# Kernel optimization log

Hardware: AMD Instinct MI355X
Metric: run time of the kernel (lower is better)

The kernel has to match this reference:

```python
"""One inference step of a hybrid streaming encoder: 4 interleaved layers. Layer i uses token mixer
(i mod 4): 0 = S5 diagonal complex state-space + GLU, 1 = differential attention, 2 = multi-head latent
attention, 3 = chunked spatial-gating MLP. Every layer is followed by a squared-ReLU MLP. Each sub-layer
uses pre-RMSNorm with adaLN shift / scale / gate from a per-sequence conditioning vector. A final RMSNorm
is applied. Softmax mixers use a block-causal mask over chunks of CHUNK = 64 frames.

Inputs:
  x_prompt (BATCH, SEQ, D_MODEL), x_sample (DEC_BATCH, DEC_SEQ, D_MODEL)
  c_prompt (BATCH, D_MODEL), c_sample (DEC_BATCH, D_MODEL)
  state_s5_re / state_s5_im (DEC_BATCH, S5_GROUPS, S5_STATE)
  cache_diff_k / cache_diff_v (DEC_BATCH, PAST_LEN, DIFF_HEADS, 2*DIFF_DH)   (K stored after rotary)
  cache_mla_ckv (DEC_BATCH, PAST_LEN, MLA_KV_RANK), cache_mla_krope (DEC_BATCH, PAST_LEN, MLA_ROPE)
  then the weights.

Output tuple:
  0  y_prompt (BATCH, SEQ, D_MODEL)
  1  y_sample (DEC_BATCH, DEC_SEQ, D_MODEL)
  2,3  S5 final state re / im, prompt (BATCH, S5_GROUPS, S5_STATE)
  4,5  S5 updated state re / im, sample (DEC_BATCH, S5_GROUPS, S5_STATE)
  6,7  diff-attn K / V rows, prompt (BATCH, SEQ, DIFF_HEADS, 2*DIFF_DH)
  8,9  diff-attn K / V rows, sample (DEC_BATCH, DEC_SEQ, DIFF_HEADS, 2*DIFF_DH)
  10,11  MLA latent / rotary-key rows, prompt (BATCH, SEQ, MLA_KV_RANK), (BATCH, SEQ, MLA_ROPE)
  12,13  MLA latent / rotary-key rows, sample (DEC_BATCH, DEC_SEQ, MLA_KV_RANK), (DEC_BATCH, DEC_SEQ, MLA_ROPE)
  14  spatial-gating v rows opening a new 128-chunk, sample (DEC_BATCH, DEC_SEQ, SGU_WIDTH)
"""
import math
import jax
import jax.numpy as jnp
from jax import lax

D_MODEL = 1024
BATCH = 4
SEQ = 8192
DEPTH = 4
DEC_BATCH = 16
DEC_SEQ = 64
PAST_LEN = 4096

CHUNK = 64
N_MIXERS = 4
Q_BLOCK = 128
NORM_EPS = 1e-6
ROPE_THETA = 10000.0
NEG_INF = -1e30
D_FF = 4 * D_MODEL

S5_GROUP = 16
S5_GROUPS = D_MODEL // S5_GROUP
S5_STATE = 64
S5_SCAN_BLOCK = 128
S5_DT_MIN = 1e-3
S5_DT_MAX = 1e-1

DIFF_HEADS = 8
DIFF_DH = D_MODEL // (2 * DIFF_HEADS)
DIFF_LAYER = 1
LAMBDA_INIT = 0.8 - 0.6 * math.exp(-0.3 * DIFF_LAYER)

MLA_HEADS = 16
MLA_Q_RANK = 256
MLA_KV_RANK = 128
MLA_NOPE = 64
MLA_ROPE = 32
MLA_V = 64
MLA_SCALE = (MLA_NOPE + MLA_ROPE) ** -0.5

SGU_CHUNK = 128
SGU_WIDTH = 2 * D_MODEL
SGU_GROUPS = 8
SGU_GDIM = SGU_WIDTH // SGU_GROUPS


def rmsnorm(x, g):
    xf = x.astype(jnp.float32)
    y = xf * lax.rsqrt(jnp.mean(xf * xf, axis=-1, keepdims=True) + NORM_EPS)
    return (y * g.astype(jnp.float32)).astype(x.dtype)


def modulate(x, g, shift, scale):
    return rmsnorm(x, g) * (1.0 + scale[:, None, :]) + shift[:, None, :]


def rope(x, pos):
    half = x.shape[-1] // 2
    inv_freq = ROPE_THETA ** (-jnp.arange(half, dtype=jnp.float32) / half)
    ang = pos.astype(jnp.float32)[:, None] * inv_freq[None, :]
    cos = jnp.cos(ang)[:, None, :]
    sin = jnp.sin(ang)[:, None, :]
    xf = x.astype(jnp.float32)
    x1, x2 = xf[..., :half], xf[..., half:]
    return jnp.concatenate([x1 * cos - x2 * sin, x1 * sin + x2 * cos], axis=-1).astype(x.dtype)


def block_causal_sweep(fn, q_parts, seq_len):
    nb = seq_len // Q_BLOCK
    key_chunk = jnp.arange(seq_len) // CHUNK

    def to_blocks(a):
        return jnp.moveaxis(a.reshape((a.shape[0], nb, Q_BLOCK) + a.shape[2:]), 1, 0)

    def body(args):
        j, qs = args
        q_chunk = (j * Q_BLOCK + jnp.arange(Q_BLOCK)) // CHUNK
        mask = key_chunk[None, :] <= q_chunk[:, None]
        return fn(qs, mask)

    out = lax.map(body, (jnp.arange(nb), tuple(to_blocks(a) for a in q_parts)))
    out = jnp.moveaxis(out, 0, 1)
    return out.reshape((out.shape[0], seq_len) + out.shape[3:])


def _lin_combine(e1, e2):
    a1, b1 = e1
    a2, b2 = e2
    return a1 * a2, a2 * b1 + b2


def s5_mixer(h, h0_re, h0_im, a_re, a_im, b_re, b_im, c_re, c_im, d, log_dt, w_glu_a, w_glu_b):
    B, L, _ = h.shape
    f32 = jnp.float32
    lam = lax.complex(a_re.astype(f32), a_im.astype(f32))
    dt = jnp.exp(log_dt.astype(f32))[:, None]
    a_bar = jnp.exp(lam * dt)
    b_bar = ((a_bar - 1.0) / lam)[..., None] * lax.complex(b_re.astype(f32), b_im.astype(f32))
    c_mat = lax.complex(c_re.astype(f32), c_im.astype(f32))
    u = h.astype(f32).reshape(B, L, S5_GROUPS, S5_GROUP)
    if h0_re is None:
        h0 = jnp.zeros((B, S5_GROUPS, S5_STATE), jnp.complex64)
    else:
        h0 = lax.complex(h0_re.astype(f32), h0_im.astype(f32))
    T = S5_SCAN_BLOCK if L % S5_SCAN_BLOCK == 0 else L
    ub = jnp.moveaxis(u.reshape(B, L // T, T, S5_GROUPS, S5_GROUP), 1, 0)

    def block(hc, u_blk):
        bu = jnp.einsum('gpc,btgc->btgp', b_bar, u_blk.astype(jnp.complex64))
        bu = bu.at[:, 0].add(a_bar * hc)
        a = jnp.broadcast_to(a_bar, bu.shape)
        _, hs = lax.associative_scan(_lin_combine, (a, bu), axis=1)
        y = jnp.real(jnp.einsum('gcp,btgp->btgc', c_mat, hs))
        return hs[:, -1], y

    h_last, ys = lax.scan(block, h0, ub)
    y = jnp.moveaxis(ys, 0, 1).reshape(B, L, D_MODEL) + d.astype(f32) * h.astype(f32)
    z = jax.nn.gelu(y).astype(h.dtype)
    out = (z @ w_glu_a) * jax.nn.sigmoid(z @ w_glu_b)
    return out, jnp.real(h_last).astype(h.dtype), jnp.imag(h_last).astype(h.dtype)


def diff_core(q, k, v, lam, mask):
    s = jnp.einsum('bqhcd,bkhcd->bhcqk', q, k, preferred_element_type=jnp.float32) * (DIFF_DH ** -0.5)
    if mask is not None:
        s = jnp.where(mask, s, NEG_INF)
    p = jax.nn.softmax(s, axis=-1)
    a = p[:, :, 0] - lam * p[:, :, 1]
    return jnp.einsum('bhqk,bkhe->bqhe', a, v).astype(v.dtype)


def diff_attn_mixer(h, pos, cache_k, cache_v, w_qkv, lq1, lk1, lq2, lk2, g_sub, w_o):
    B, L, _ = h.shape
    q, k, v = jnp.split(h @ w_qkv, 3, axis=-1)
    q = rope(q.reshape(B, L, 2 * DIFF_HEADS, DIFF_DH), pos).reshape(B, L, DIFF_HEADS, 2, DIFF_DH)
    k = rope(k.reshape(B, L, 2 * DIFF_HEADS, DIFF_DH), pos).reshape(B, L, DIFF_HEADS, 2, DIFF_DH)
    v = v.reshape(B, L, DIFF_HEADS, 2 * DIFF_DH)
    f32 = jnp.float32
    lam = (jnp.exp(jnp.sum(lq1.astype(f32) * lk1.astype(f32)))
           - jnp.exp(jnp.sum(lq2.astype(f32) * lk2.astype(f32))) + LAMBDA_INIT)
    if cache_k is None:
        o = block_causal_sweep(lambda qs, m: diff_core(qs[0], k, v, lam, m), (q,), L)
    else:
        P = cache_k.shape[1]
        k_all = jnp.concatenate([cache_k.reshape(B, P, DIFF_HEADS, 2, DIFF_DH), k], axis=1)
        v_all = jnp.concatenate([cache_v, v], axis=1)
        o = diff_core(q, k_all, v_all, lam, None)
    o = rmsnorm(o, g_sub) * (1.0 - LAMBDA_INIT)
    out = o.reshape(B, L, D_MODEL) @ w_o
    return out, k.reshape(B, L, DIFF_HEADS, 2 * DIFF_DH), v


def mla_core(q_nope, q_rope, k_nope, k_rope, v, mask):
    s = (jnp.einsum('bqhn,bkhn->bhqk', q_nope, k_nope, preferred_element_type=jnp.float32)
         + jnp.einsum('bqhe,bke->bhqk', q_rope, k_rope, preferred_element_type=jnp.float32)) * MLA_SCALE
    if mask is not None:
        s = jnp.where(mask, s, NEG_INF)
    p = jax.nn.softmax(s, axis=-1)
    return jnp.einsum('bhqk,bkhv->bqhv', p, v).astype(v.dtype)


def mla_mixer(h, pos, cache_ckv, cache_krope, w_dq, g_q, w_uq, w_dkv, g_kv, w_uk, w_uv, w_o):
    B, L, _ = h.shape
    q = (rmsnorm(h @ w_dq, g_q) @ w_uq).reshape(B, L, MLA_HEADS, MLA_NOPE + MLA_ROPE)
    q_nope = q[..., :MLA_NOPE]
    q_rope = rope(q[..., MLA_NOPE:], pos)
    kv = h @ w_dkv
    ckv = rmsnorm(kv[..., :MLA_KV_RANK], g_kv)
    krope = rope(kv[..., None, MLA_KV_RANK:], pos)[:, :, 0]
    if cache_ckv is None:
        ckv_all, krope_all = ckv, krope
    else:
        ckv_all = jnp.concatenate([cache_ckv, ckv], axis=1)
        krope_all = jnp.concatenate([cache_krope, krope], axis=1)
    k_nope = jnp.einsum('bkr,rhn->bkhn', ckv_all, w_uk)
    v = jnp.einsum('bkr,rhv->bkhv', ckv_all, w_uv)
    if cache_ckv is None:
        o = block_causal_sweep(lambda qs, m: mla_core(qs[0], qs[1], k_nope, krope_all, v, m),
                               (q_nope, q_rope), L)
    else:
        o = mla_core(q_nope, q_rope, k_nope, krope_all, v, None)
    out = o.reshape(B, L, MLA_HEADS * MLA_V) @ w_o
    return out, ckv, krope


def sgu_mixer(h, w_in, g_v, w_s, b_s, w_out):
    B, L, _ = h.shape
    u, v = jnp.split(jax.nn.gelu(h @ w_in), 2, axis=-1)
    v = rmsnorm(v, g_v)
    T = min(L, SGU_CHUNK)
    vb = v.reshape(B, L // T, T, SGU_GROUPS, SGU_GDIM)
    w = jnp.tril(w_s[:, :T, :T])
    sv = jnp.einsum('gts,bnsgd->bntgd', w, vb) + b_s[:, :T].T[:, :, None]
    out = (u * sv.reshape(B, L, SGU_WIDTH)) @ w_out
    return out, v


def sq_relu_mlp(h, w_up, w_down):
    return jnp.square(jax.nn.relu(h @ w_up)) @ w_down


def run_trunk(x, c, pos, past, p):
    new = {}
    cond = jax.nn.silu(c)
    for i in range(DEPTH):
        mod = cond @ p['w_ada'][i] + p['b_ada'][i]
        sh1, sc1, gt1, sh2, sc2, gt2 = jnp.split(mod, 6, axis=-1)
        h = modulate(x, p['g_mix'][i], sh1, sc1)
        kind = i % N_MIXERS
        if kind == 0:
            h0_re = None if past is None else past['s5_re']
            h0_im = None if past is None else past['s5_im']
            out, new['s5_re'], new['s5_im'] = s5_mixer(
                h, h0_re, h0_im, p['s5_a_re'], p['s5_a_im'], p['s5_b_re'], p['s5_b_im'],
                p['s5_c_re'], p['s5_c_im'], p['s5_d'], p['s5_log_dt'], p['s5_w_glu_a'], p['s5_w_glu_b'])
        elif kind == 1:
            ck = None if past is None else past['diff_k']
            cv = None if past is None else past['diff_v']
            out, new['diff_k'], new['diff_v'] = diff_attn_mixer(
                h, pos, ck, cv, p['diff_w_qkv'], p['diff_lambda_q1'], p['diff_lambda_k1'],
                p['diff_lambda_q2'], p['diff_lambda_k2'], p['diff_g_sub'], p['diff_w_o'])
        elif kind == 2:
            cc = None if past is None else past['mla_ckv']
            cr = None if past is None else past['mla_krope']
            out, new['mla_ckv'], new['mla_krope'] = mla_mixer(
                h, pos, cc, cr, p['mla_w_dq'], p['mla_g_q'], p['mla_w_uq'], p['mla_w_dkv'],
                p['mla_g_kv'], p['mla_w_uk'], p['mla_w_uv'], p['mla_w_o'])
        else:
            out, new['sgu_v'] = sgu_mixer(h, p['sgu_w_in'], p['sgu_g_v'], p['sgu_w_s'],
                                          p['sgu_b_s'], p['sgu_w_out'])
        x = x + (1.0 + gt1)[:, None, :] * out
        h = modulate(x, p['g_ffn'][i], sh2, sc2)
        x = x + (1.0 + gt2)[:, None, :] * sq_relu_mlp(h, p['w_up'][i], p['w_down'][i])
    return rmsnorm(x, p['g_final']), new


def setup_inputs(seed: int = 0) -> dict:
    key = jax.random.key(seed)
    keys = list(jax.random.split(key, 64))
    f32 = jnp.float32
    counter = [0]

    def nxt():
        k = keys[counter[0]]
        counter[0] += 1
        return k

    def nrm(shape, scale=1.0):
        return jax.random.normal(nxt(), shape, f32) * scale

    D = D_MODEL
    G, P, C = S5_GROUPS, S5_STATE, S5_GROUP
    n_idx = jnp.arange(P, dtype=f32)[None, :]
    out = {}
    out['x_prompt'] = nrm((BATCH, SEQ, D))
    out['x_sample'] = nrm((DEC_BATCH, DEC_SEQ, D))
    out['c_prompt'] = nrm((BATCH, D))
    out['c_sample'] = nrm((DEC_BATCH, D))
    out['state_s5_re'] = nrm((DEC_BATCH, G, P), 0.3)
    out['state_s5_im'] = nrm((DEC_BATCH, G, P), 0.3)
    out['cache_diff_k'] = nrm((DEC_BATCH, PAST_LEN, DIFF_HEADS, 2 * DIFF_DH))
    out['cache_diff_v'] = nrm((DEC_BATCH, PAST_LEN, DIFF_HEADS, 2 * DIFF_DH))
    out['cache_mla_ckv'] = nrm((DEC_BATCH, PAST_LEN, MLA_KV_RANK))
    out['cache_mla_krope'] = nrm((DEC_BATCH, PAST_LEN, MLA_ROPE))
    out['w_ada'] = nrm((DEPTH, D, 6 * D), 0.1 * D ** -0.5)
    out['b_ada'] = nrm((DEPTH, 6 * D), 0.01)
    out['g_mix'] = 1.0 + nrm((DEPTH, D), 0.05)
    out['g_ffn'] = 1.0 + nrm((DEPTH, D), 0.05)
    out['w_up'] = nrm((DEPTH, D, D_FF), D ** -0.5)
    out['w_down'] = nrm((DEPTH, D_FF, D), D_FF ** -0.5)
    out['g_final'] = 1.0 + nrm((D,), 0.05)
    out['s5_a_re'] = -0.5 + nrm((G, P), 0.01)
    out['s5_a_im'] = math.pi * n_idx + nrm((G, P), 0.01)
    out['s5_b_re'] = nrm((G, P, C), (2 * C) ** -0.5)
    out['s5_b_im'] = nrm((G, P, C), (2 * C) ** -0.5)
    out['s5_c_re'] = nrm((G, C, P), (2 * P) ** -0.5)
    out['s5_c_im'] = nrm((G, C, P), (2 * P) ** -0.5)
    out['s5_d'] = nrm((D,))
    out['s5_log_dt'] = jax.random.uniform(nxt(), (G,), f32, math.log(S5_DT_MIN), math.log(S5_DT_MAX))
    out['s5_w_glu_a'] = nrm((D, D), D ** -0.5)
    out['s5_w_glu_b'] = nrm((D, D), D ** -0.5)
    out['diff_w_qkv'] = nrm((D, 3 * D), D ** -0.5)
    out['diff_lambda_q1'] = nrm((DIFF_DH,), 0.1)
    out['diff_lambda_k1'] = nrm((DIFF_DH,), 0.1)
    out['diff_lambda_q2'] = nrm((DIFF_DH,), 0.1)
    out['diff_lambda_k2'] = nrm((DIFF_DH,), 0.1)
    out['diff_g_sub'] = 1.0 + nrm((2 * DIFF_DH,), 0.05)
    out['diff_w_o'] = nrm((D, D), D ** -0.5)
    out['mla_w_dq'] = nrm((D, MLA_Q_RANK), D ** -0.5)
    out['mla_g_q'] = 1.0 + nrm((MLA_Q_RANK,), 0.05)
    out['mla_w_uq'] = nrm((MLA_Q_RANK, MLA_HEADS * (MLA_NOPE + MLA_ROPE)), MLA_Q_RANK ** -0.5)
    out['mla_w_dkv'] = nrm((D, MLA_KV_RANK + MLA_ROPE), D ** -0.5)
    out['mla_g_kv'] = 1.0 + nrm((MLA_KV_RANK,), 0.05)
    out['mla_w_uk'] = nrm((MLA_KV_RANK, MLA_HEADS, MLA_NOPE), MLA_KV_RANK ** -0.5)
    out['mla_w_uv'] = nrm((MLA_KV_RANK, MLA_HEADS, MLA_V), MLA_KV_RANK ** -0.5)
    out['mla_w_o'] = nrm((MLA_HEADS * MLA_V, D), (MLA_HEADS * MLA_V) ** -0.5)
    out['sgu_w_in'] = nrm((D, 2 * SGU_WIDTH), D ** -0.5)
    out['sgu_g_v'] = 1.0 + nrm((SGU_WIDTH,), 0.05)
    out['sgu_w_s'] = nrm((SGU_GROUPS, SGU_CHUNK, SGU_CHUNK), SGU_CHUNK ** -0.5)
    out['sgu_b_s'] = 1.0 + nrm((SGU_GROUPS, SGU_CHUNK), 0.05)
    out['sgu_w_out'] = nrm((SGU_WIDTH, D), SGU_WIDTH ** -0.5)
    return out


def reference(x_prompt, x_sample, c_prompt, c_sample, state_s5_re, state_s5_im,
              cache_diff_k, cache_diff_v, cache_mla_ckv, cache_mla_krope,
              w_ada, b_ada, g_mix, g_ffn, w_up, w_down, g_final,
              s5_a_re, s5_a_im, s5_b_re, s5_b_im, s5_c_re, s5_c_im, s5_d, s5_log_dt,
              s5_w_glu_a, s5_w_glu_b,
              diff_w_qkv, diff_lambda_q1, diff_lambda_k1, diff_lambda_q2, diff_lambda_k2,
              diff_g_sub, diff_w_o,
              mla_w_dq, mla_g_q, mla_w_uq, mla_w_dkv, mla_g_kv, mla_w_uk, mla_w_uv, mla_w_o,
              sgu_w_in, sgu_g_v, sgu_w_s, sgu_b_s, sgu_w_out):
    params = {
        'w_ada': w_ada, 'b_ada': b_ada, 'g_mix': g_mix, 'g_ffn': g_ffn,
        'w_up': w_up, 'w_down': w_down, 'g_final': g_final,
        's5_a_re': s5_a_re, 's5_a_im': s5_a_im, 's5_b_re': s5_b_re, 's5_b_im': s5_b_im,
        's5_c_re': s5_c_re, 's5_c_im': s5_c_im, 's5_d': s5_d, 's5_log_dt': s5_log_dt,
        's5_w_glu_a': s5_w_glu_a, 's5_w_glu_b': s5_w_glu_b,
        'diff_w_qkv': diff_w_qkv, 'diff_lambda_q1': diff_lambda_q1, 'diff_lambda_k1': diff_lambda_k1,
        'diff_lambda_q2': diff_lambda_q2, 'diff_lambda_k2': diff_lambda_k2,
        'diff_g_sub': diff_g_sub, 'diff_w_o': diff_w_o,
        'mla_w_dq': mla_w_dq, 'mla_g_q': mla_g_q, 'mla_w_uq': mla_w_uq, 'mla_w_dkv': mla_w_dkv,
        'mla_g_kv': mla_g_kv, 'mla_w_uk': mla_w_uk, 'mla_w_uv': mla_w_uv, 'mla_w_o': mla_w_o,
        'sgu_w_in': sgu_w_in, 'sgu_g_v': sgu_g_v, 'sgu_w_s': sgu_w_s, 'sgu_b_s': sgu_b_s,
        'sgu_w_out': sgu_w_out,
    }
    past = {
        's5_re': state_s5_re, 's5_im': state_s5_im,
        'diff_k': cache_diff_k, 'diff_v': cache_diff_v,
        'mla_ckv': cache_mla_ckv, 'mla_krope': cache_mla_krope,
    }
    pos_p = jnp.arange(x_prompt.shape[1], dtype=jnp.int32)
    pos_s = cache_diff_k.shape[1] + jnp.arange(x_sample.shape[1], dtype=jnp.int32)
    y_prompt, sp = run_trunk(x_prompt, c_prompt, pos_p, None, params)
    y_sample, ss = run_trunk(x_sample, c_sample, pos_s, past, params)
    return (y_prompt, y_sample,
            sp['s5_re'], sp['s5_im'], ss['s5_re'], ss['s5_im'],
            sp['diff_k'], sp['diff_v'], ss['diff_k'], ss['diff_v'],
            sp['mla_ckv'], sp['mla_krope'], ss['mla_ckv'], ss['mla_krope'],
            ss['sgu_v'])
```

## Files before the change

kernel.hip:

```cpp
#include <hip/hip_runtime.h>
#include <hip/hip_cooperative_groups.h>
#include <stdint.h>
#include <stdio.h>
namespace cg = cooperative_groups;

#ifndef MK_SINGLE
#define MK_SINGLE 1
#endif

typedef unsigned short bf16_t;
typedef __attribute__((ext_vector_type(8))) short bf16x8;
typedef __attribute__((ext_vector_type(4))) short s16x4;
typedef __attribute__((ext_vector_type(4))) unsigned u32x4;
typedef __attribute__((ext_vector_type(16))) float f32x16;
typedef __bf16 bf2_t __attribute__((ext_vector_type(2)));
typedef float fl2_t __attribute__((ext_vector_type(2)));
#define DI __device__ __forceinline__
#define MFMA(a, b, c) __builtin_amdgcn_mfma_f32_32x32x16_bf16((a), (b), (c), 0, 0, 0)

constexpr int NTP = 32768, NTS = 1024, NT = 33792;
constexpr int SLK = 4160;
constexpr int KROWS = 99328;
constexpr float NORM_EPS = 1e-6f;
constexpr float LAMBDA_INIT = 0.35550906759096933f;
constexpr float L2E = 1.4426950408889634f;

constexpr size_t O_S5RP = (size_t)NT * 1024, O_S5IP = O_S5RP + 16384, O_S5RS = O_S5IP + 16384, O_S5IS = O_S5RS + 65536,
                 O_DKP = O_S5IS + 65536, O_DVP = O_DKP + (size_t)NTP * 1024, O_DKS = O_DVP + (size_t)NTP * 1024,
                 O_DVS = O_DKS + (size_t)NTS * 1024, O_CKP = O_DVS + (size_t)NTS * 1024, O_KRP = O_CKP + (size_t)NTP * 128,
                 O_CKS = O_KRP + (size_t)NTP * 32, O_KRS = O_CKS + (size_t)NTS * 128, O_SGV = O_KRS + (size_t)NTS * 32;

constexpr size_t W_CTRL = 0;
constexpr size_t W_LAM = 16384;
constexpr size_t W_MODP = W_LAM + 256;
constexpr size_t W_MOD = W_MODP + 8ull * 20 * 24576 * 4;
constexpr size_t W_AP = W_MOD + 20ull * 24576 * 4;
constexpr size_t W_BBAR = W_AP + 64ull * 65 * 64 * 8;
constexpr size_t W_E = W_BBAR + 64ull * 64 * 16 * 8;
constexpr size_t W_CH = W_E + 64ull * 16 * 2048 * 2;
constexpr size_t W_MEND = W_CH + 64ull * 1024 * 128 * 2;
constexpr size_t W_WS1 = W_MEND + 64ull * 128 * 1024 * 2;
constexpr size_t W_WS2 = W_WS1 + 8ull * 128 * 128 * 2;
constexpr size_t W_WUP = W_WS2 + 8ull * 128 * 128 * 2;
constexpr size_t W_WDN = W_WUP + 4ull * 4096 * 1024 * 2;
constexpr size_t W_GLU = W_WDN + 4ull * 4096 * 1024 * 2;
constexpr size_t W_QKV = W_GLU + 2048ull * 1024 * 2;
constexpr size_t W_DWO = W_QKV + 3072ull * 1024 * 2;
constexpr size_t W_MD = W_DWO + 1024ull * 1024 * 2;
constexpr size_t W_MUQ = W_MD + 512ull * 1024 * 2;
constexpr size_t W_MUKV = W_MUQ + 1536ull * 256 * 2;
constexpr size_t W_MWO = W_MUKV + 2048ull * 128 * 2;
constexpr size_t W_SIN = W_MWO + 1024ull * 1024 * 2;
constexpr size_t W_SOUT = W_SIN + 4096ull * 1024 * 2;
constexpr size_t W_H = W_SOUT + 1024ull * 2048 * 2;
constexpr size_t W_BIG = W_H + (size_t)NT * 1024 * 2;
constexpr size_t B_HG = 0, B_SLOC = 94371840ull, B_Z = 115343360ull;
constexpr size_t B_ACT = 0;
constexpr size_t B_QB = 0, B_KB = 69206016ull, B_VTD = 272629760ull, B_OB = 476053504ull;
constexpr size_t B_RAW = 0, B_CQ = 51904512ull, B_OBM = 0, B_CKV = 69206016ull, B_KR = 94633984ull, B_QM = 100990976ull,
                 B_KN = 204800000ull, B_VTM = 408223744ull;
constexpr size_t B_U = 0, B_VRAW = 138412032ull, B_VTS = 276824064ull, B_G = 415236096ull;
constexpr size_t WS_NEED = W_BIG + 611647488ull;

struct P {
  const float* in[47];
  float* out;
  unsigned char* ws;
  int lo, hi;
};

DI unsigned pack2(float a, float b) {
  fl2_t f = {a, b};
  bf2_t r = __builtin_convertvector(f, bf2_t);
  return __builtin_bit_cast(unsigned, r);
}
DI bf16_t f2bf(float a) { return (bf16_t)(pack2(a, 0.f) & 0xffffu); }
DI float bf2f(bf16_t v) { return __uint_as_float(((unsigned)v) << 16); }
DI float gelu_t(float x) {
  float u = 0.7978845608028654f * (x + 0.044715f * x * x * x);
  float t = 1.f - 2.f / (__expf(2.f * u) + 1.f);
  return 0.5f * x * (1.f + t);
}
DI float sigmoid_f(float x) { return 1.f / (1.f + __expf(-x)); }
DI int batch_of(int row) { return row < NTP ? (row >> 13) : 4 + ((row - NTP) >> 6); }
DI int pos_of(int row) { return row < NTP ? (row & 8191) : 4096 + ((row - NTP) & 63); }
DI int krow_of(int row) { return row < NTP ? row : NTP + ((row - NTP) >> 6) * SLK + 4096 + ((row - NTP) & 63); }
DI void rope_cs(int pos, float invf, float& c, float& s) {
  double t = (double)pos * (double)invf * 0.15915494309189535;
  t -= __builtin_rint(t);
  float ft = (float)t;
  c = __builtin_amdgcn_cosf(ft);
  s = __builtin_amdgcn_sinf(ft);
}
DI float wave_sum(float v) {
#pragma unroll
  for (int o = 32; o > 0; o >>= 1) v += __shfl_xor(v, o);
  return v;
}

constexpr int LST = 72;
template <class AF, class BF, class EPI>
DI void gemm_tile(bf16_t* smem, AF af, BF bf, int nkt, EPI epi) {
  const int tid = threadIdx.x, lane = tid & 63, wave = tid >> 6;
  const int wm = wave >> 1, wn = wave & 1, r = lane & 31, h = lane >> 5;
  bf16_t* sA = smem;
  bf16_t* sB = smem + 2 * 128 * LST;
  f32x16 acc[2][2];
#pragma unroll
  for (int a = 0; a < 2; ++a)
#pragma unroll
    for (int b = 0; b < 2; ++b)
#pragma unroll
      for (int i = 0; i < 16; ++i) acc[a][b][i] = 0.f;
  const int lr = tid >> 3, lc = (tid & 7) * 8;
  uint4 ra[4], rb[4];
#pragma unroll
  for (int i = 0; i < 4; ++i) {
    ra[i] = *(const uint4*)(af(lr + 32 * i, 0) + lc);
    rb[i] = *(const uint4*)(bf(lr + 32 * i, 0) + lc);
  }
#pragma unroll
  for (int i = 0; i < 4; ++i) {
    *(uint4*)(sA + (lr + 32 * i) * LST + lc) = ra[i];
    *(uint4*)(sB + (lr + 32 * i) * LST + lc) = rb[i];
  }
  __syncthreads();
  for (int kt = 0; kt < nkt; ++kt) {
    const bool more = (kt + 1 < nkt);
    if (more) {
#pragma unroll
      for (int i = 0; i < 4; ++i) {
        ra[i] = *(const uint4*)(af(lr + 32 * i, kt + 1) + lc);
        rb[i] = *(const uint4*)(bf(lr + 32 * i, kt + 1) + lc);
      }
    }
    const bf16_t* pa = sA + (kt & 1) * 128 * LST + (wm * 64 + r) * LST + h * 8;
    const bf16_t* pb = sB + (kt & 1) * 128 * LST + (wn * 64 + r) * LST + h * 8;
#pragma unroll
    for (int ks = 0; ks < 4; ++ks) {
      bf16x8 a0 = *(const bf16x8*)(pa + ks * 16);
      bf16x8 a1 = *(const bf16x8*)(pa + 32 * LST + ks * 16);
      bf16x8 b0 = *(const bf16x8*)(pb + ks * 16);
      bf16x8 b1 = *(const bf16x8*)(pb + 32 * LST + ks * 16);
      acc[0][0] = MFMA(a0, b0, acc[0][0]);
      acc[0][1] = MFMA(a0, b1, acc[0][1]);
      acc[1][0] = MFMA(a1, b0, acc[1][0]);
      acc[1][1] = MFMA(a1, b1, acc[1][1]);
    }
    if (more) {
      const int nb = ((kt + 1) & 1) * 128 * LST;
#pragma unroll
      for (int i = 0; i < 4; ++i) {
        *(uint4*)(sA + nb + (lr + 32 * i) * LST + lc) = ra[i];
        *(uint4*)(sB + nb + (lr + 32 * i) * LST + lc) = rb[i];
      }
    }
    __syncthreads();
  }
#pragma unroll
  for (int mi = 0; mi < 2; ++mi)
#pragma unroll
    for (int g = 0; g < 4; ++g) {
      float4 v0 = {acc[mi][0][4 * g], acc[mi][0][4 * g + 1], acc[mi][0][4 * g + 2], acc[mi][0][4 * g + 3]};
      float4 v1 = {acc[mi][1][4 * g], acc[mi][1][4 * g + 1], acc[mi][1][4 * g + 2], acc[mi][1][4 * g + 3]};
      epi(wm * 64 + mi * 32 + 8 * g + 4 * h, wn * 64 + r, v0, v1);
      __builtin_amdgcn_sched_barrier(0);
    }
}


template <class EPI>
DI void gemm_tile256(bf16_t* smem, const bf16_t* __restrict__ Ab, int lda, const bf16_t* __restrict__ Bb, int ldb, int nkt, EPI epi) {
  const int tid = threadIdx.x, lane = tid & 63, wave = tid >> 6;
  const int wm = wave >> 1, wn = wave & 1, r = lane & 31, h = lane >> 5;
  bf16_t* sA = smem;
  bf16_t* sB = smem + 256 * LST;
  f32x16 acc[4][2];
#pragma unroll
  for (int a = 0; a < 4; ++a)
#pragma unroll
    for (int b = 0; b < 2; ++b)
#pragma unroll
      for (int i = 0; i < 16; ++i) acc[a][b][i] = 0.f;
  const int lr = tid >> 3, lc = (tid & 7) * 8;
  u32x4 rg[12];
  unsigned offa = (unsigned)(lr * lda + lc), offb = (unsigned)(lr * ldb + lc);
  const unsigned sta = 32u * lda, stb = 32u * ldb;
#pragma unroll
  for (int i = 0; i < 8; ++i) rg[i] = *(const u32x4*)(Ab + (offa + i * sta));
#pragma unroll
  for (int i = 0; i < 4; ++i) rg[8 + i] = *(const u32x4*)(Bb + (offb + i * stb));
  for (int kt = 0; kt < nkt; ++kt) {
    __syncthreads();
#pragma unroll
    for (int i = 0; i < 8; ++i) *(u32x4*)(sA + (lr + 32 * i) * LST + lc) = rg[i];
#pragma unroll
    for (int i = 0; i < 4; ++i) *(u32x4*)(sB + (lr + 32 * i) * LST + lc) = rg[8 + i];
    __syncthreads();
    if (kt + 1 < nkt) {
      offa += 64u; offb += 64u;
#pragma unroll
      for (int i = 0; i < 8; ++i) rg[i] = *(const u32x4*)(Ab + (offa + i * sta));
#pragma unroll
      for (int i = 0; i < 4; ++i) rg[8 + i] = *(const u32x4*)(Bb + (offb + i * stb));
    }
    const bf16_t* pa = sA + (wm * 128 + r) * LST + h * 8;
    const bf16_t* pb = sB + (wn * 64 + r) * LST + h * 8;
#pragma unroll
    for (int ks = 0; ks < 4; ++ks) {
      const bf16x8 b0 = *(const bf16x8*)(pb + ks * 16);
      const bf16x8 b1 = *(const bf16x8*)(pb + 32 * LST + ks * 16);
#pragma unroll
      for (int mi = 0; mi < 4; ++mi) {
        const bf16x8 a = *(const bf16x8*)(pa + mi * 32 * LST + ks * 16);
        acc[mi][0] = MFMA(a, b0, acc[mi][0]);
        acc[mi][1] = MFMA(a, b1, acc[mi][1]);
      }
    }
  }
  __syncthreads();
#pragma unroll
  for (int mi = 0; mi < 4; ++mi)
#pragma unroll
    for (int g = 0; g < 4; ++g) {
      float4 v0 = {acc[mi][0][4 * g], acc[mi][0][4 * g + 1], acc[mi][0][4 * g + 2], acc[mi][0][4 * g + 3]};
      float4 v1 = {acc[mi][1][4 * g], acc[mi][1][4 * g + 1], acc[mi][1][4 * g + 2], acc[mi][1][4 * g + 3]};
      epi(wm * 128 + mi * 32 + 8 * g + 4 * h, wn * 64 + r, v0, v1);
      __builtin_amdgcn_sched_barrier(0);
    }
}

template <bool SPLIT, class EPI>
DI void run_gemm256(bf16_t* smem, const bf16_t* A, int lda, const bf16_t* B, int ldb, int mtiles, int ntiles, int nkt, EPI epi) {
  const int T = mtiles * ntiles, G = gridDim.x;
  int full = T, S = 1;
  if (SPLIT) {
    const int R = T % G;
    if (R > 0) {
      full = T - R;
      S = 16;
      while (S > 1 && (S * R > G || S > nkt)) S >>= 1;
    }
  }
  const int items = full + (T - full) * S;
  const int vb = ((G & 7) == 0) ? (int)((blockIdx.x & 7) * (G >> 3) + (blockIdx.x >> 3)) : (int)blockIdx.x;
  for (int it = vb; it < items; it += G) {
    int t = it, k0 = 0, nk = nkt; bool part = false;
    if (it >= full) { const int j = it - full; t = full + j / S; nk = nkt / S; k0 = (j % S) * nk; part = (S > 1); }
    const int mt = t / ntiles, nt = t % ntiles;
    const bf16_t* a0 = A + (long)mt * 256 * lda + k0 * 64;
    const bf16_t* b0 = B + (long)nt * 128 * ldb + k0 * 64;
    gemm_tile256(smem, a0, lda, b0, ldb, nk,
                 [=](int row0, int col, float4 v0, float4 v1) { epi(mt * 256 + row0, nt * 128 + col, v0, v1, part); });
  }
}

DI float f4get(const float4& v, int j) { return j == 0 ? v.x : (j == 1 ? v.y : (j == 2 ? v.z : v.w)); }

template <class F>
DI void prep_w(bf16_t* dst, int K, int N, int ld, F colsrc) {
  const long total = (long)N * (K / 8);
  for (long idx = (long)blockIdx.x * 256 + threadIdx.x; idx < total; idx += (long)gridDim.x * 256) {
    const int n = (int)(idx % N);
    const int kg = (int)(idx / N);
    const float* s = colsrc(n);
    uint4 o = {0u, 0u, 0u, 0u};
    if (s) {
      s += (long)kg * 8 * ld;
      float v0 = s[0], v1 = s[(long)ld], v2 = s[2l * ld], v3 = s[3l * ld], v4 = s[4l * ld], v5 = s[5l * ld], v6 = s[6l * ld], v7 = s[7l * ld];
      o.x = pack2(v0, v1); o.y = pack2(v2, v3); o.z = pack2(v4, v5); o.w = pack2(v6, v7);
    }
    *(uint4*)(dst + (long)n * K + kg * 8) = o;
  }
}

DI void phase0(const P& p, float* smf) {
  unsigned char* ws = p.ws;
  const int gt = blockIdx.x * 256 + threadIdx.x, gs = gridDim.x * 256;
  {
    float* modp = (float*)(ws + W_MODP);
#ifndef REP_M
#define REP_M 1
#endif
#pragma unroll 1
    for (int rep = 0; rep < REP_M; ++rep)
    for (int it = blockIdx.x; it < 768; it += gridDim.x) {
      const int kc = it / 96, ch = it % 96;
      __syncthreads();
      for (int e = threadIdx.x; e < 20 * 128; e += 256) {
        const int m = e >> 7, k = e & 127;
        const float c = (m < 4) ? p.in[2][m * 1024 + kc * 128 + k] : p.in[3][(m - 4) * 1024 + kc * 128 + k];
        smf[k * 20 + m] = c / (1.f + __expf(-c));
      }
      __syncthreads();
      const int n = ch * 256 + threadIdx.x;
      const int layer = n / 6144, col = n % 6144;
      const float* w = p.in[10] + ((long)(layer * 1024 + kc * 128)) * 6144 + col;
      float acc[20];
#pragma unroll
      for (int m = 0; m < 20; ++m) acc[m] = 0.f;
      for (int k = 0; k < 128; ++k) {
        const float wv = w[(long)k * 6144];
#pragma unroll
        for (int m = 0; m < 20; ++m) acc[m] += smf[k * 20 + m] * wv;
      }
#pragma unroll
      for (int m = 0; m < 20; ++m) modp[(long)(kc * 20 + m) * 24576 + n] = acc[m];
    }
  }
  {
    float2* ap = (float2*)(ws + W_AP);
    for (int idx = gt; idx < 64 * 65 * 64; idx += gs) {
      const int g = idx / (65 * 64), tau = (idx / 64) % 65, pp = idx & 63;
      const float dt = expf(p.in[24][g]);
      const float are = p.in[17][g * 64 + pp], aim = p.in[18][g * 64 + pp];
      const float mag = expf(are * dt * (float)tau);
      double t = (double)aim * (double)dt * (double)tau * 0.15915494309189535;
      t -= __builtin_rint(t);
      const float ft = (float)t;
      ap[idx] = make_float2(mag * __builtin_amdgcn_cosf(ft), mag * __builtin_amdgcn_sinf(ft));
    }
    float2* bb = (float2*)(ws + W_BBAR);
    for (int idx = gt; idx < 64 * 64 * 16; idx += gs) {
      const int g = idx / 1024, pp = (idx >> 4) & 63;
      const float dt = expf(p.in[24][g]);
      const float are = p.in[17][g * 64 + pp], aim = p.in[18][g * 64 + pp];
      const float mag = expf(are * dt);
      double t = (double)aim * (double)dt * 0.15915494309189535;
      t -= __builtin_rint(t);
      const float ft = (float)t;
      const float nr = mag * __builtin_amdgcn_cosf(ft) - 1.f, ni = mag * __builtin_amdgcn_sinf(ft);
      const float den = are * are + aim * aim;
      const float qr = (nr * are + ni * aim) / den, qi = (ni * are - nr * aim) / den;
      const float br = p.in[19][idx], bi = p.in[20][idx];
      bb[idx] = make_float2(qr * br - qi * bi, qr * bi + qi * br);
    }
  }
  if (gt == 0) {
    float s1 = 0.f, s2 = 0.f;
    for (int i = 0; i < 64; ++i) { s1 += p.in[28][i] * p.in[29][i]; s2 += p.in[30][i] * p.in[31][i]; }
    *(float*)(ws + W_LAM) = expf(s1) - expf(s2) + LAMBDA_INIT;
  }
  {
    bf16_t* w1 = (bf16_t*)(ws + W_WS1);
    bf16_t* w2 = (bf16_t*)(ws + W_WS2);
    const float* wsrc = p.in[44];
    for (int idx = gt; idx < 8 * 128 * 128; idx += gs) {
      const int g = idx >> 14, t = (idx >> 7) & 127, s = idx & 127;
      w1[idx] = f2bf(s <= t ? wsrc[idx] : 0.f);
      const int tt = t & 63, ss = s & 63;
      w2[idx] = f2bf(((t >> 6) == (s >> 6) && ss <= tt) ? wsrc[(g * 128 + tt) * 128 + ss] : 0.f);
    }
  }
#ifndef REP_W
#define REP_W 1
#endif
#pragma unroll 1
  for (int rep = 0; rep < REP_W; ++rep) {
  for (int l = 0; l < 4; ++l) {
    const float* up = p.in[14] + (long)l * 1024 * 4096;
    prep_w((bf16_t*)(ws + W_WUP) + (long)l * 4096 * 1024, 1024, 4096, 4096, [=](int n) { return up + n; });
    const float* dn = p.in[15] + (long)l * 4096 * 1024;
    prep_w((bf16_t*)(ws + W_WDN) + (long)l * 1024 * 4096, 4096, 1024, 1024, [=](int n) { return dn + n; });
  }
  {
    const float* ga = p.in[25]; const float* gb = p.in[26];
    prep_w((bf16_t*)(ws + W_GLU), 1024, 2048, 1024, [=](int n) { const int sp = n >> 6, w = n & 63; return ((w < 32) ? ga : gb) + sp * 32 + (w & 31); });
    const float* s = p.in[27];
    prep_w((bf16_t*)(ws + W_QKV), 1024, 3072, 3072, [=](int n) { return s + n; });
    const float* s2 = p.in[33];
    prep_w((bf16_t*)(ws + W_DWO), 1024, 1024, 1024, [=](int n) { return s2 + n; });
    const float* dq = p.in[34];
    prep_w((bf16_t*)(ws + W_MD), 1024, 256, 256, [=](int n) { return dq + n; });
    const float* dkv = p.in[37];
    prep_w((bf16_t*)(ws + W_MD) + 256 * 1024, 1024, 256, 160, [=](int n) -> const float* {
      if (n < 128) return dkv + n;
      const int w = n - 128;
      if (w < 16) return dkv + 128 + w;
      if (w >= 32 && w < 48) return dkv + 144 + (w - 32);
      return nullptr;
    });
    const float* uq = p.in[36];
    prep_w((bf16_t*)(ws + W_MUQ), 256, 1536, 1536, [=](int n) {
      if (n < 1024) return uq + (n >> 6) * 96 + (n & 63);
      const int sp = (n - 1024) >> 6, w = (n - 1024) & 63, half = w >> 5, ix = w & 31;
      const int head = sp * 2 + (ix >> 4), i = ix & 15;
      return uq + head * 96 + 64 + half * 16 + i;
    });
    const float* uk = p.in[39]; const float* uv = p.in[40];
    prep_w((bf16_t*)(ws + W_MUKV), 128, 2048, 1024, [=](int n) { return n < 1024 ? uk + n : uv + (n - 1024); });
    const float* mwo = p.in[41];
    prep_w((bf16_t*)(ws + W_MWO), 1024, 1024, 1024, [=](int n) { return mwo + n; });
    const float* sin_ = p.in[42];
    prep_w((bf16_t*)(ws + W_SIN), 1024, 4096, 4096, [=](int n) { return sin_ + n; });
    const float* sout = p.in[46];
    prep_w((bf16_t*)(ws + W_SOUT), 2048, 1024, 1024, [=](int n) { return sout + n; });
  }
  }
}

DI void phase1(const P& p) {
  unsigned char* ws = p.ws;
  const int gt = blockIdx.x * 256 + threadIdx.x, gs = gridDim.x * 256;
  {
    const float* modp = (const float*)(ws + W_MODP);
    float* mod = (float*)(ws + W_MOD);
    for (int idx = gt; idx < 20 * 24576; idx += gs) {
      const int n = idx % 24576;
      float s = p.in[11][n];
#pragma unroll
      for (int kc = 0; kc < 8; ++kc) s += modp[(long)kc * 20 * 24576 + idx];
      mod[idx] = s;
    }
  }
  const float2* ap = (const float2*)(ws + W_AP);
  const float2* bb = (const float2*)(ws + W_BBAR);
  const float* cre = p.in[21]; const float* cim = p.in[22];
  {
    bf16_t* E = (bf16_t*)(ws + W_E);
    for (int idx = gt; idx < 64 * 16 * 2048; idx += gs) {
      const int g = idx >> 15, co = (idx >> 11) & 15, j = idx & 2047;
      float v = 0.f;
      if (j < 1024) {
        const int tau = 63 - (j >> 4), ci = j & 15;
        for (int pp = 0; pp < 64; ++pp) {
          const float2 a = ap[(g * 65 + tau) * 64 + pp];
          const float2 b = bb[(g * 64 + pp) * 16 + ci];
          const float cr = cre[(g * 16 + co) * 64 + pp], cimv = cim[(g * 16 + co) * 64 + pp];
          const float abr = a.x * b.x - a.y * b.y, abi = a.x * b.y + a.y * b.x;
          v += cr * abr - cimv * abi;
        }
        if (tau == 0 && co == ci) v += p.in[23][g * 16 + co];
      }
      E[idx] = f2bf(v);
    }
    bf16_t* CH = (bf16_t*)(ws + W_CH);
    for (int idx = gt; idx < 64 * 1024 * 128; idx += gs) {
      const int g = idx >> 17, m = (idx >> 7) & 1023, q = idx & 127;
      const int t = m >> 4, co = m & 15, pp = q & 63;
      const float2 a = ap[(g * 65 + t + 1) * 64 + pp];
      const float cr = cre[(g * 16 + co) * 64 + pp], cimv = cim[(g * 16 + co) * 64 + pp];
      const float zr = cr * a.x - cimv * a.y, zi = cr * a.y + cimv * a.x;
      CH[idx] = f2bf(q < 64 ? zr : -zi);
    }
    bf16_t* ME = (bf16_t*)(ws + W_MEND);
    for (int idx = gt; idx < 64 * 128 * 1024; idx += gs) {
      const int g = idx >> 17, q = (idx >> 10) & 127, k = idx & 1023;
      const int s = k >> 4, c = k & 15, pp = q & 63;
      const float2 a = ap[(g * 65 + 63 - s) * 64 + pp];
      const float2 b = bb[(g * 64 + pp) * 16 + c];
      ME[idx] = f2bf(q < 64 ? (a.x * b.x - a.y * b.y) : (a.x * b.y + a.y * b.x));
    }
  }
}

template <int MODE>
DI void phase_modulate(const P& p, int layer, int which) {
  unsigned char* ws = p.ws;
  const float* mod = (const float*)(ws + W_MOD);
  const float* gam = (which == 0 ? p.in[12] : p.in[13]) + layer * 1024;
  const int lane = threadIdx.x & 63;
  const int wv = blockIdx.x * 4 + (threadIdx.x >> 6), nwv = gridDim.x * 4;
  bf16_t* H = (bf16_t*)(ws + W_H);
  bf16_t* HG = (bf16_t*)(ws + W_BIG + B_HG);
  for (int row = wv; row < NT; row += nwv) {
    const float* x = (MODE == 1) ? (row < NTP ? p.in[0] + (long)row * 1024 : p.in[1] + (long)(row - NTP) * 1024) : p.out + (long)row * 1024;
    float4 v[4];
    float ss = 0.f;
#pragma unroll
    for (int i = 0; i < 4; ++i) {
      v[i] = *(const float4*)(x + lane * 4 + 256 * i);
      ss += v[i].x * v[i].x + v[i].y * v[i].y + v[i].z * v[i].z + v[i].w * v[i].w;
    }
    ss = wave_sum(ss);
    const float rinv = rsqrtf(ss * (1.f / 1024.f) + NORM_EPS);
    const int b = batch_of(row);
    const float* sh = mod + (long)b * 24576 + layer * 6144 + (which * 3) * 1024;
    const float* sc = sh + 1024;
#pragma unroll
    for (int i = 0; i < 4; ++i) {
      const int col = lane * 4 + 256 * i;
      const float4 g4 = *(const float4*)(gam + col), sh4 = *(const float4*)(sh + col), sc4 = *(const float4*)(sc + col);
      const float h0 = v[i].x * rinv * g4.x * (1.f + sc4.x) + sh4.x;
      const float h1 = v[i].y * rinv * g4.y * (1.f + sc4.y) + sh4.y;
      const float h2 = v[i].z * rinv * g4.z * (1.f + sc4.z) + sh4.z;
      const float h3 = v[i].w * rinv * g4.w * (1.f + sc4.w) + sh4.w;
      uint2 o = {pack2(h0, h1), pack2(h2, h3)};
      if (MODE == 1) {
        *(float4*)(p.out + (long)row * 1024 + col) = v[i];
        const int g = col >> 4, c = col & 15, n = row >> 6, s = row & 63;
        *(uint2*)(HG + ((long)(g * 640 + n)) * 1152 + s * 16 + c) = o;
      } else {
        *(uint2*)(H + (long)row * 1024 + col) = o;
      }
    }
  }
}

DI void phase_s5_carry(const P& p) {
  unsigned char* ws = p.ws;
  const float2* ap = (const float2*)(ws + W_AP);
  const float* sloc = (const float*)(ws + W_BIG + B_SLOC);
  bf16_t* HG = (bf16_t*)(ws + W_BIG + B_HG);
  const int gt = blockIdx.x * 256 + threadIdx.x, gs = gridDim.x * 256;
  for (int idx = gt; idx < 64 * 20 * 64; idx += gs) {
    const int g = idx / 1280, bb = (idx >> 6) % 20, pp = idx & 63;
    const float2 a = ap[(g * 65 + 64) * 64 + pp];
    if (bb < 4) {
      float hr = 0.f, hi = 0.f;
#pragma unroll 8
      for (int k = 0; k < 128; ++k) {
        const long n = (long)g * 640 + bb * 128 + k;
        HG[n * 1152 + 1024 + pp] = f2bf(hr);
        HG[n * 1152 + 1088 + pp] = f2bf(hi);
        const float sr = sloc[n * 128 + pp], si = sloc[n * 128 + 64 + pp];
        const float nr = a.x * hr - a.y * hi + sr, ni = a.x * hi + a.y * hr + si;
        hr = nr; hi = ni;
      }
      p.out[O_S5RP + (bb * 64 + g) * 64 + pp] = hr;
      p.out[O_S5IP + (bb * 64 + g) * 64 + pp] = hi;
    } else {
      const int b = bb - 4;
      const long n = (long)g * 640 + 512 + b;
      float hr = p.in[4][(b * 64 + g) * 64 + pp], hi = p.in[5][(b * 64 + g) * 64 + pp];
      HG[n * 1152 + 1024 + pp] = f2bf(hr);
      HG[n * 1152 + 1088 + pp] = f2bf(hi);
      const float sr = sloc[n * 128 + pp], si = sloc[n * 128 + 64 + pp];
      p.out[O_S5RS + (b * 64 + g) * 64 + pp] = a.x * hr - a.y * hi + sr;
      p.out[O_S5IS + (b * 64 + g) * 64 + pp] = a.x * hi + a.y * hr + si;
    }
  }
}

DI const float* mod_ptr(const P& p, int layer, int k) { return (const float*)(p.ws + W_MOD) + layer * 6144 + k * 1024; }

DI void phase_s5a(const P& p, bf16_t* smem) {
  const bf16_t* HG = (const bf16_t*)(p.ws + W_BIG + B_HG);
  const bf16_t* ME = (const bf16_t*)(p.ws + W_MEND);
  float* sloc = (float*)(p.ws + W_BIG + B_SLOC);
  for (int t = blockIdx.x; t < 64 * 5; t += gridDim.x) {
    const int g = t / 5, mi = t % 5;
    const bf16_t* a0 = HG + (long)(g * 640 + mi * 128) * 1152;
    const bf16_t* b0 = ME + (long)g * 128 * 1024;
    float* o = sloc + (long)(g * 640 + mi * 128) * 128;
    gemm_tile(smem, [=](int r, int kt) { return a0 + (long)r * 1152 + kt * 64; }, [=](int r, int kt) { return b0 + (long)r * 1024 + kt * 64; }, 16,
              [=](int row0, int col, float4 v0, float4 v1) {
#pragma unroll
                for (int j = 0; j < 4; ++j) {
                  o[(long)(row0 + j) * 128 + col] = f4get(v0, j);
                  o[(long)(row0 + j) * 128 + col + 32] = f4get(v1, j);
                }
              });
  }
}

DI void phase_s5b(const P& p, bf16_t* smem) {
  const bf16_t* HG = (const bf16_t*)(p.ws + W_BIG + B_HG);
  const bf16_t* E = (const bf16_t*)(p.ws + W_E);
  const bf16_t* CH = (const bf16_t*)(p.ws + W_CH);
  bf16_t* Z = (bf16_t*)(p.ws + W_BIG + B_Z);
  for (int t = blockIdx.x; t < 64 * 5 * 8; t += gridDim.x) {
    const int g = t / 40, mi = (t % 40) >> 3, j = 7 - (t & 7);
    const int nE = 2 * j + 2;
    const bf16_t* a0 = HG + (long)(g * 640 + mi * 128) * 1152;
    const bf16_t* e0 = E + (long)g * 16 * 2048;
    const bf16_t* c0 = CH + ((long)g * 1024 + j * 128) * 128;
    gemm_tile(smem,
              [=](int r, int kt) { const int k = kt < nE ? kt : 16 + kt - nE; return a0 + (long)r * 1152 + k * 64; },
              [=](int r, int kt) -> const bf16_t* {
                if (kt < nE) { const int tt = 8 * j + (r >> 4), co = r & 15; return e0 + co * 2048 + (63 - tt) * 16 + kt * 64; }
                return c0 + (long)r * 128 + (kt - nE) * 64;
              },
              nE + 2,
              [=](int row0, int col, float4 v0, float4 v1) {
#pragma unroll
                for (int q = 0; q < 4; ++q) {
                  const int n = mi * 128 + row0 + q;
                  if (n < 528) {
                    const int c0_ = col, c1_ = col + 32;
                    const long tok0 = (long)n * 64 + 8 * j + (c0_ >> 4), tok1 = (long)n * 64 + 8 * j + (c1_ >> 4);
                    Z[tok0 * 1024 + g * 16 + (c0_ & 15)] = f2bf(gelu_t(f4get(v0, q)));
                    Z[tok1 * 1024 + g * 16 + (c1_ & 15)] = f2bf(gelu_t(f4get(v1, q)));
                  }
                }
              });
  }
}

template <class EPI>
DI void run_gemm(bf16_t* smem, const bf16_t* A, int lda, const bf16_t* B, int ldb, int mtiles, int ntiles, int nkt, EPI epi) {
  const int G_ = gridDim.x;
  const int vb_ = ((G_ & 7) == 0) ? (int)((blockIdx.x & 7) * (G_ >> 3) + (blockIdx.x >> 3)) : (int)blockIdx.x;
  for (int t = vb_; t < mtiles * ntiles; t += G_) {
    const int mt = t / ntiles, nt = t % ntiles;
    const bf16_t* a0 = A + (long)mt * 128 * lda;
    const bf16_t* b0 = B + (long)nt * 128 * ldb;
    gemm_tile(smem, [=](int r, int kt) { return a0 + (long)r * lda + kt * 64; }, [=](int r, int kt) { return b0 + (long)r * ldb + kt * 64; }, nkt,
              [=](int row0, int col, float4 v0, float4 v1) { epi(mt * 128 + row0, nt * 128 + col, v0, v1); });
  }
}

DI void resid_add(const P& p, const float* gate, int row0, int col, float4 v0, float4 v1, bool part) {
  const float* gb = gate + (long)batch_of(row0) * 24576;
  const float g0 = 1.f + gb[col], g1 = 1.f + gb[col + 32];
  if (part) {
#pragma unroll
    for (int j = 0; j < 4; ++j) {
      float* x = p.out + (long)(row0 + j) * 1024;
      atomicAdd(x + col, g0 * f4get(v0, j));
      atomicAdd(x + col + 32, g1 * f4get(v1, j));
    }
  } else {
#pragma unroll
    for (int j = 0; j < 4; ++j) {
      float* x = p.out + (long)(row0 + j) * 1024;
      x[col] += g0 * f4get(v0, j);
      x[col + 32] += g1 * f4get(v1, j);
    }
  }
}

DI void phase_glu(const P& p, bf16_t* smem) {
  const float* gate = mod_ptr(p, 0, 2);
  run_gemm256<false>(smem, (const bf16_t*)(p.ws + W_BIG + B_Z), 1024, (const bf16_t*)(p.ws + W_GLU), 1024, 132, 16, 16,
           [=](int row0, int col, float4 v0, float4 v1, bool) {
             const int oc = (col >> 6) * 32 + (col & 31);
             const float g0 = 1.f + gate[(long)batch_of(row0) * 24576 + oc];
#pragma unroll
             for (int j = 0; j < 4; ++j) {
               float* x = p.out + (long)(row0 + j) * 1024 + oc;
               *x += g0 * f4get(v0, j) * sigmoid_f(f4get(v1, j));
             }
           });
}

DI void phase_mlp_up(const P& p, bf16_t* smem, int layer) {
  bf16_t* act = (bf16_t*)(p.ws + W_BIG + B_ACT);
  run_gemm256<false>(smem, (const bf16_t*)(p.ws + W_H), 1024, (const bf16_t*)(p.ws + W_WUP) + (long)layer * 4096 * 1024, 1024, 132, 32, 16,
           [=](int row0, int col, float4 v0, float4 v1, bool) {
#pragma unroll
             for (int j = 0; j < 4; ++j) {
               const float a = fmaxf(f4get(v0, j), 0.f), b = fmaxf(f4get(v1, j), 0.f);
               act[(long)(row0 + j) * 4096 + col] = f2bf(a * a);
               act[(long)(row0 + j) * 4096 + col + 32] = f2bf(b * b);
             }
           });
}

DI void phase_mlp_down(const P& p, bf16_t* smem, int layer) {
  const float* gate = mod_ptr(p, layer, 5);
  run_gemm256<true>(smem, (const bf16_t*)(p.ws + W_BIG + B_ACT), 4096, (const bf16_t*)(p.ws + W_WDN) + (long)layer * 1024 * 4096, 4096, 132, 8, 64,
           [=](int row0, int col, float4 v0, float4 v1, bool part) { resid_add(p, gate, row0, col, v0, v1, part); });
}

DI void phase_proj_resid(const P& p, bf16_t* smem, const bf16_t* A, int K, const bf16_t* B, int layer) {
  const float* gate = mod_ptr(p, layer, 2);
  run_gemm256<true>(smem, A, K, B, K, 132, 8, K / 64, [=](int row0, int col, float4 v0, float4 v1, bool part) { resid_add(p, gate, row0, col, v0, v1, part); });
}

DI int vperm_key(int key) { const int q = (key >> 2) & 3; const int q2 = ((q & 1) << 1) | (q >> 1); return (key & ~15) | (q2 << 2); }
DI void store_t4(bf16_t* dst, float4 v) { *(uint2*)dst = make_uint2(pack2(v.x, v.y), pack2(v.z, v.w)); }

DI void phase_qkv(const P& p, bf16_t* smem) {
  unsigned char* big = p.ws + W_BIG;
  bf16_t* Qb = (bf16_t*)(big + B_QB);
  bf16_t* Kb = (bf16_t*)(big + B_KB);
  bf16_t* VT = (bf16_t*)(big + B_VTD);
  const float qscale = 0.125f * L2E;
  run_gemm(smem, (const bf16_t*)(p.ws + W_H), 1024, (const bf16_t*)(p.ws + W_QKV), 1024, 264, 24, 16,
           [=](int row0, int col, float4 v0, float4 v1) {
             const int region = col >> 10;
             if (region < 2) {
               const int d = col & 31;
               const float invf = exp2f(-(float)d * (13.287712379549449f / 32.f));
#pragma unroll
               for (int j = 0; j < 4; ++j) {
                 const int row = row0 + j;
                 float c, s;
                 rope_cs(pos_of(row), invf, c, s);
                 const float x1 = f4get(v0, j), x2 = f4get(v1, j);
                 const float o1 = x1 * c - x2 * s, o2 = x1 * s + x2 * c;
                 if (region == 0) {
                   Qb[(long)row * 1024 + col] = f2bf(o1 * qscale);
                   Qb[(long)row * 1024 + col + 32] = f2bf(o2 * qscale);
                 } else {
                   const int kc = col - 1024;
                   float* ko = (row < NTP) ? p.out + O_DKP + (long)row * 1024 : p.out + O_DKS + (long)(row - NTP) * 1024;
                   ko[kc] = o1; ko[kc + 32] = o2;
                   const long kr = krow_of(row);
                   Kb[kr * 1024 + kc] = f2bf(o1);
                   Kb[kr * 1024 + kc + 32] = f2bf(o2);
                 }
               }
             } else {
               const int vc = col - 2048;
#pragma unroll
               for (int j = 0; j < 4; ++j) {
                 const int row = row0 + j;
                 float* vo = (row < NTP) ? p.out + O_DVP + (long)row * 1024 : p.out + O_DVS + (long)(row - NTP) * 1024;
                 vo[vc] = f4get(v0, j); vo[vc + 32] = f4get(v1, j);
               }
               long base; int Lk, key;
               if (row0 < NTP) { const int b = row0 >> 13; key = row0 & 8191; Lk = 8192; base = (long)b * 1024 * 8192; }
               else { const int b = (row0 - NTP) >> 6; key = 4096 + ((row0 - NTP) & 63); Lk = SLK; base = 4l * 1024 * 8192 + (long)b * 1024 * SLK; }
               store_t4(VT + base + (long)vc * Lk + vperm_key(key), v0);
               store_t4(VT + base + (long)(vc + 32) * Lk + vperm_key(key), v1);
             }
           });
  {
    const float* ck = p.in[6]; const float* cv = p.in[7];
    const long gt = (long)blockIdx.x * 256 + threadIdx.x, gs = (long)gridDim.x * 256;
    for (long idx = gt; idx < 16l * 4096 * 128; idx += gs) {
      const long rowc = idx >> 7; const int c8 = (int)(idx & 127) * 8;
      const int b = (int)(rowc >> 12), jk = (int)(rowc & 4095);
      const float4 a = *(const float4*)(ck + rowc * 1024 + c8), bq = *(const float4*)(ck + rowc * 1024 + c8 + 4);
      uint4 o = {pack2(a.x, a.y), pack2(a.z, a.w), pack2(bq.x, bq.y), pack2(bq.z, bq.w)};
      *(uint4*)(Kb + ((long)NTP + (long)b * SLK + jk) * 1024 + c8) = o;
    }
    for (long idx = gt; idx < 16l * 512 * 1024; idx += gs) {
      const int hd = (int)(idx & 1023); const long t = idx >> 10;
      const int kg = (int)(t & 511), b = (int)(t >> 9);
      const float* src = cv + ((long)b * 4096 + kg * 8) * 1024 + hd;
      const float v0 = src[0], v1 = src[1024], v2 = src[2048], v3 = src[3072], v4 = src[4096], v5 = src[5120], v6 = src[6144], v7 = src[7168];
      bf16_t* vd = VT + 4l * 1024 * 8192 + (long)b * 1024 * SLK + (long)hd * SLK;
      *(uint2*)(vd + vperm_key(kg * 8)) = make_uint2(pack2(v0, v1), pack2(v2, v3));
      *(uint2*)(vd + vperm_key(kg * 8 + 4)) = make_uint2(pack2(v4, v5), pack2(v6, v7));
    }
  }
}

DI void phase_mla_down(const P& p, bf16_t* smem) {
  unsigned char* big = p.ws + W_BIG;
  float* raw = (float*)(big + B_RAW);
  bf16_t* KR = (bf16_t*)(big + B_KR);
  run_gemm(smem, (const bf16_t*)(p.ws + W_H), 1024, (const bf16_t*)(p.ws + W_MD), 1024, 264, 4, 16,
           [=](int row0, int col, float4 v0, float4 v1) {
             if (col < 384) {
#pragma unroll
               for (int j = 0; j < 4; ++j) {
                 raw[(long)(row0 + j) * 384 + col] = f4get(v0, j);
                 raw[(long)(row0 + j) * 384 + col + 32] = f4get(v1, j);
               }
             } else if (col < 400) {
               const int i = col - 384;
               const float invf = exp2f(-(float)i * (13.287712379549449f / 16.f));
#pragma unroll
               for (int j = 0; j < 4; ++j) {
                 const int row = row0 + j;
                 float c, s;
                 rope_cs(pos_of(row), invf, c, s);
                 const float x1 = f4get(v0, j), x2 = f4get(v1, j);
                 const float o1 = x1 * c - x2 * s, o2 = x1 * s + x2 * c;
                 float* ko = (row < NTP) ? p.out + O_KRP + (long)row * 32 : p.out + O_KRS + (long)(row - NTP) * 32;
                 ko[i] = o1; ko[16 + i] = o2;
                 const long kr = krow_of(row);
                 KR[kr * 32 + i] = f2bf(o1); KR[kr * 32 + 16 + i] = f2bf(o2);
               }
             }
           });
  {
    bf16_t* CKV = (bf16_t*)(big + B_CKV);
    const float* cc = p.in[8]; const float* cr = p.in[9];
    const long gt = (long)blockIdx.x * 256 + threadIdx.x, gs = (long)gridDim.x * 256;
    for (long idx = gt; idx < 16l * 4096 * 16; idx += gs) {
      const long rowc = idx >> 4; const int c8 = (int)(idx & 15) * 8;
      const int b = (int)(rowc >> 12), jk = (int)(rowc & 4095);
      const float4 a = *(const float4*)(cc + rowc * 128 + c8), bq = *(const float4*)(cc + rowc * 128 + c8 + 4);
      uint4 o = {pack2(a.x, a.y), pack2(a.z, a.w), pack2(bq.x, bq.y), pack2(bq.z, bq.w)};
      *(uint4*)(CKV + ((long)NTP + (long)b * SLK + jk) * 128 + c8) = o;
    }
    for (long idx = gt; idx < 16l * 4096 * 4; idx += gs) {
      const long rowc = idx >> 2; const int c8 = (int)(idx & 3) * 8;
      const int b = (int)(rowc >> 12), jk = (int)(rowc & 4095);
      const float4 a = *(const float4*)(cr + rowc * 32 + c8), bq = *(const float4*)(cr + rowc * 32 + c8 + 4);
      uint4 o = {pack2(a.x, a.y), pack2(a.z, a.w), pack2(bq.x, bq.y), pack2(bq.z, bq.w)};
      *(uint4*)(KR + ((long)NTP + (long)b * SLK + jk) * 32 + c8) = o;
    }
  }
}

DI void phase_mla_norm(const P& p) {
  unsigned char* big = p.ws + W_BIG;
  const float* raw = (const float*)(big + B_RAW);
  bf16_t* CQ = (bf16_t*)(big + B_CQ);
  bf16_t* CKV = (bf16_t*)(big + B_CKV);
  const int lane = threadIdx.x & 63;
  const int wv = blockIdx.x * 4 + (threadIdx.x >> 6), nwv = gridDim.x * 4;
  const float4 gq = *(const float4*)(p.in[35] + lane * 4);
  const float2 gk = *(const float2*)(p.in[38] + lane * 2);
  for (int row = wv; row < NT; row += nwv) {
    const float4 q = *(const float4*)(raw + (long)row * 384 + lane * 4);
    const float2 k = *(const float2*)(raw + (long)row * 384 + 256 + lane * 2);
    const float sq = wave_sum(q.x * q.x + q.y * q.y + q.z * q.z + q.w * q.w);
    const float sk = wave_sum(k.x * k.x + k.y * k.y);
    const float rq = rsqrtf(sq * (1.f / 256.f) + NORM_EPS), rk = rsqrtf(sk * (1.f / 128.f) + NORM_EPS);
    *(uint2*)(CQ + (long)row * 256 + lane * 4) = make_uint2(pack2(q.x * rq * gq.x, q.y * rq * gq.y), pack2(q.z * rq * gq.z, q.w * rq * gq.w));
    const float c0 = k.x * rk * gk.x, c1 = k.y * rk * gk.y;
    float* co = (row < NTP) ? p.out + O_CKP + (long)row * 128 : p.out + O_CKS + (long)(row - NTP) * 128;
    *(float2*)(co + lane * 2) = make_float2(c0, c1);
    *(unsigned*)(CKV + (long)krow_of(row) * 128 + lane * 2) = pack2(c0, c1);
  }
}

DI void phase_mla_up(const P& p, bf16_t* smem) {
  unsigned char* big = p.ws + W_BIG;
  bf16_t* QM = (bf16_t*)(big + B_QM);
  bf16_t* KN = (bf16_t*)(big + B_KN);
  bf16_t* VT = (bf16_t*)(big + B_VTM);
  const float qscale = 0.10206207261596577f * L2E;
  run_gemm(smem, (const bf16_t*)(big + B_CQ), 256, (const bf16_t*)(p.ws + W_MUQ), 256, 264, 12, 4,
           [=](int row0, int col, float4 v0, float4 v1) {
             if (col < 1024) {
               const int o = (col >> 6) * 96 + (col & 63);
#pragma unroll
               for (int j = 0; j < 4; ++j) {
                 QM[(long)(row0 + j) * 1536 + o] = f2bf(f4get(v0, j) * qscale);
                 QM[(long)(row0 + j) * 1536 + o + 32] = f2bf(f4get(v1, j) * qscale);
               }
             } else {
               const int sp = (col - 1024) >> 6, ix = col & 31;
               const int head = sp * 2 + (ix >> 4), i = ix & 15;
               const float invf = exp2f(-(float)i * (13.287712379549449f / 16.f));
#pragma unroll
               for (int j = 0; j < 4; ++j) {
                 const int row = row0 + j;
                 float c, s;
                 rope_cs(pos_of(row), invf, c, s);
                 const float x1 = f4get(v0, j), x2 = f4get(v1, j);
                 QM[(long)row * 1536 + head * 96 + 64 + i] = f2bf((x1 * c - x2 * s) * qscale);
                 QM[(long)row * 1536 + head * 96 + 80 + i] = f2bf((x1 * s + x2 * c) * qscale);
               }
             }
           });
  run_gemm(smem, (const bf16_t*)(big + B_CKV), 128, (const bf16_t*)(p.ws + W_MUKV), 128, 776, 16, 2,
           [=](int row0, int col, float4 v0, float4 v1) {
             if (col < 1024) {
#pragma unroll
               for (int j = 0; j < 4; ++j) {
                 KN[(long)(row0 + j) * 1024 + col] = f2bf(f4get(v0, j));
                 KN[(long)(row0 + j) * 1024 + col + 32] = f2bf(f4get(v1, j));
               }
             } else {
               const int vc = col - 1024;
               long base; int Lk, key;
               if (row0 < NTP) { const int b = row0 >> 13; key = row0 & 8191; Lk = 8192; base = (long)b * 1024 * 8192; }
               else { const int b = (row0 - NTP) / SLK; key = (row0 - NTP) - b * SLK; Lk = SLK; base = 4l * 1024 * 8192 + (long)b * 1024 * SLK; }
               store_t4(VT + base + (long)vc * Lk + vperm_key(key), v0);
               store_t4(VT + base + (long)(vc + 32) * Lk + vperm_key(key), v1);
             }
           });
}

DI void phase_sgu_in(const P& p, bf16_t* smem) {
  unsigned char* big = p.ws + W_BIG;
  bf16_t* U = (bf16_t*)(big + B_U);
  bf16_t* VR = (bf16_t*)(big + B_VRAW);
  run_gemm256<false>(smem, (const bf16_t*)(p.ws + W_H), 1024, (const bf16_t*)(p.ws + W_SIN), 1024, 132, 32, 16,
           [=](int row0, int col, float4 v0, float4 v1, bool) {
             bf16_t* dst = (col < 2048) ? U + col : VR + (col - 2048);
#pragma unroll
             for (int j = 0; j < 4; ++j) {
               dst[(long)(row0 + j) * 2048] = f2bf(gelu_t(f4get(v0, j)));
               dst[(long)(row0 + j) * 2048 + 32] = f2bf(gelu_t(f4get(v1, j)));
             }
           });
}

DI void phase_sgu_norm(const P& p, float* smf) {
  unsigned char* big = p.ws + W_BIG;
  const bf16_t* VR = (const bf16_t*)(big + B_VRAW);
  bf16_t* VTS = (bf16_t*)(big + B_VTS);
  const float* gv = p.in[43];
  const int lane = threadIdx.x & 63, wave = threadIdx.x >> 6;
  for (int itq = blockIdx.x; itq < 528 * 4; itq += gridDim.x) {
    const int c64 = itq >> 2, qd = itq & 3;
    __syncthreads();
    for (int s = wave; s < 64; s += 4) {
      const bf16_t* rowp = VR + (long)(c64 * 64 + s) * 2048;
      float ss = 0.f;
#pragma unroll
      for (int i = 0; i < 4; ++i) {
        const uint4 q = *(const uint4*)(rowp + lane * 8 + 512 * i);
        const unsigned w[4] = {q.x, q.y, q.z, q.w};
#pragma unroll
        for (int e = 0; e < 4; ++e) {
          const float a = __uint_as_float(w[e] << 16), b = __uint_as_float(w[e] & 0xffff0000u);
          ss += a * a + b * b;
        }
      }
      ss = wave_sum(ss);
      if (lane == 0) smf[s] = rsqrtf(ss * (1.f / 2048.f) + NORM_EPS);
    }
    __syncthreads();
    for (int task = threadIdx.x; task < 128 * 8; task += 256) {
      const int d4 = (qd * 128 + (task & 127)) * 4, sg = task >> 7;
      const float4 g4 = *(const float4*)(gv + d4);
      float v[8][4];
#pragma unroll
      for (int j = 0; j < 8; ++j) {
        const int s = sg * 8 + j;
        const uint2 q = *(const uint2*)(VR + (long)(c64 * 64 + s) * 2048 + d4);
        const float rs = smf[s];
        v[j][0] = __uint_as_float(q.x << 16) * rs * g4.x;
        v[j][1] = __uint_as_float(q.x & 0xffff0000u) * rs * g4.y;
        v[j][2] = __uint_as_float(q.y << 16) * rs * g4.z;
        v[j][3] = __uint_as_float(q.y & 0xffff0000u) * rs * g4.w;
        if (c64 >= 512) *(float4*)(p.out + O_SGV + (long)((c64 - 512) * 64 + s) * 2048 + d4) = make_float4(v[j][0], v[j][1], v[j][2], v[j][3]);
      }
#pragma unroll
      for (int e = 0; e < 4; ++e) {
        uint4 o = {pack2(v[0][e], v[1][e]), pack2(v[2][e], v[3][e]), pack2(v[4][e], v[5][e]), pack2(v[6][e], v[7][e])};
        *(uint4*)(VTS + ((long)c64 * 2048 + d4 + e) * 64 + sg * 8) = o;
      }
    }
  }
}

DI void phase_sgu_spatial(const P& p, bf16_t* smem) {
  unsigned char* big = p.ws + W_BIG;
  const bf16_t* U = (const bf16_t*)(big + B_U);
  const bf16_t* VTS = (const bf16_t*)(big + B_VTS);
  bf16_t* G = (bf16_t*)(big + B_G);
  const float* bs = p.in[45];
  for (int t = blockIdx.x; t < 264 * 16; t += gridDim.x) {
    const int mt = t >> 4, g = (t >> 1) & 7, dt = t & 1;
    const bf16_t* a0 = (const bf16_t*)(p.ws + (mt < 256 ? W_WS1 : W_WS2)) + g * 128 * 128;
    const bf16_t* b0 = VTS + ((long)mt * 2 * 2048 + g * 256 + dt * 128) * 64;
    const bool prompt = mt < 256;
    gemm_tile(smem, [=](int r, int kt) { return a0 + r * 128 + kt * 64; }, [=](int r, int kt) { return b0 + (long)kt * 2048 * 64 + r * 64; }, 2,
              [=](int row0, int col, float4 v0, float4 v1) {
                const int gc = g * 256 + dt * 128 + col;
#pragma unroll
                for (int j = 0; j < 4; ++j) {
                  const int tr = row0 + j;
                  const float bias = bs[g * 128 + (prompt ? tr : (tr & 63))];
                  const long o = (long)(mt * 128 + tr) * 2048 + gc;
                  G[o] = f2bf(bf2f(U[o]) * (f4get(v0, j) + bias));
                  G[o + 32] = f2bf(bf2f(U[o + 32]) * (f4get(v1, j) + bias));
                }
              });
  }
}

DI void phase_final_norm(const P& p) {
  const int lane = threadIdx.x & 63;
  const int wv = blockIdx.x * 4 + (threadIdx.x >> 6), nwv = gridDim.x * 4;
  const float* gam = p.in[16];
  for (int row = wv; row < NT; row += nwv) {
    float* x = p.out + (long)row * 1024;
    float4 v[4];
    float ss = 0.f;
#pragma unroll
    for (int i = 0; i < 4; ++i) {
      v[i] = *(const float4*)(x + lane * 4 + 256 * i);
      ss += v[i].x * v[i].x + v[i].y * v[i].y + v[i].z * v[i].z + v[i].w * v[i].w;
    }
    ss = wave_sum(ss);
    const float rinv = rsqrtf(ss * (1.f / 1024.f) + NORM_EPS);
#pragma unroll
    for (int i = 0; i < 4; ++i) {
      const int col = lane * 4 + 256 * i;
      const float4 g4 = *(const float4*)(gam + col);
      *(float4*)(x + col) = make_float4(v[i].x * rinv * g4.x, v[i].y * rinv * g4.y, v[i].z * rinv * g4.z, v[i].w * rinv * g4.w);
    }
  }
}

DI bf16x8 pack8(const f32x16& x, int s) {
  unsigned a = pack2(x[8 * s], x[8 * s + 1]), b = pack2(x[8 * s + 2], x[8 * s + 3]), c = pack2(x[8 * s + 4], x[8 * s + 5]), d = pack2(x[8 * s + 6], x[8 * s + 7]);
  uint4 u = {a, b, c, d};
  return __builtin_bit_cast(bf16x8, u);
}

DI unsigned xb_xcc_id_fwd() { return (unsigned)__builtin_amdgcn_s_getreg((3 << 11) | 20) & 0xFu; }
template <bool MLA>
DI void phase_attn(const P& p, bf16_t* smem) {
  constexpr int NKS = MLA ? 6 : 4;
  constexpr int NDT = MLA ? 2 : 4;
  constexpr int NLD = MLA ? 9 : 8;
  unsigned char* big = p.ws + W_BIG;
  const bf16_t* Q = (const bf16_t*)(big + (MLA ? B_QM : B_QB));
  const bf16_t* KK = (const bf16_t*)(big + (MLA ? B_KN : B_KB));
  const bf16_t* KR = (const bf16_t*)(big + B_KR);
  const bf16_t* VT = (const bf16_t*)(big + (MLA ? B_VTM : B_VTD));
  bf16_t* OB = (bf16_t*)(big + (MLA ? B_OBM : B_OB));
  const float lam = *(const float*)(p.ws + W_LAM);
  const float* gsub = p.in[32];
  const int tid = threadIdx.x, lane = tid & 63, wave = tid >> 6;
  const int wp = wave >> 1, wq = wave & 1, r = lane & 31, hh = lane >> 5;
  constexpr int L_K0 = 0, L_K1 = 4608, L_KR = 9216, L_V0 = MLA ? 11776 : 9216, L_V1 = 16384;
  __shared__ int s_item;
  unsigned* qctr = (unsigned*)(p.ws + W_CTRL) + 3584 + (MLA ? 64 : 0);
  const int xs = (int)(xb_xcc_id_fwd() & 7u);
  for (int pass = 0; pass < 8; ++pass) {
  const int hx = (xs + pass) & 7;
  for (;;) {
    if (tid == 0) s_item = (int)atomicAdd(&qctr[hx * 8], 1u);
    __syncthreads();
    const int jq = s_item;
    __syncthreads();
    if (jq >= 528) break;
    int b, qrow0, ntiles, Lk; long R0, vbase;
    if (jq < 16) {
      b = jq; qrow0 = NTP + b * 64; ntiles = 65; Lk = SLK;
      R0 = (long)NTP + (long)b * SLK; vbase = 4l * 1024 * 8192 + (long)b * 1024 * SLK;
    } else {
      const int i = jq - 16; const int qc = 127 - (i >> 2); b = i & 3;
      qrow0 = b * 8192 + qc * 64; ntiles = qc + 1; Lk = 8192; R0 = (long)b * 8192; vbase = (long)b * 1024 * 8192;
    }
    bf16x8 qf[NKS];
    {
      const long qr = (long)(qrow0 + wq * 32 + r);
      const bf16_t* qp = MLA ? Q + qr * 1536 + (hx * 2 + wp) * 96 + 8 * hh : Q + qr * 1024 + (hx * 2 + wp) * 64 + 8 * hh;
#pragma unroll
      for (int ks = 0; ks < NKS; ++ks) qf[ks] = *(const bf16x8*)(qp + ks * 16);
    }
    f32x16 O[NDT];
#pragma unroll
    for (int d = 0; d < NDT; ++d)
#pragma unroll
      for (int i = 0; i < 16; ++i) O[d][i] = 0.f;
    float m_run = -1e30f, l_run = 0.f;
    u32x4 ld[NLD];
#define ATT_GLOAD(KT)                                                                                                   \
  {                                                                                                                     \
    const long kr0 = R0 + (long)(KT) * 64;                                                                              \
    _Pragma("unroll") for (int j = 0; j < 4; ++j) {                                                                     \
      const int c = j >> 1, id = tid + 256 * (j & 1), key = id >> 3, ch = id & 7;                                       \
      ld[j] = *(const u32x4*)(KK + (kr0 + key) * 1024 + (hx * 2 + c) * 64 + ch * 8);                                    \
    }                                                                                                                   \
    if (!MLA) {                                                                                                         \
      _Pragma("unroll") for (int i = 0; i < 4; ++i) {                                                                   \
        const int id = tid + 256 * i, dv = id >> 3, ch = id & 7;                                                        \
        ld[4 + i] = *(const u32x4*)(VT + vbase + (long)(hx * 128 + dv) * Lk + (KT) * 64 + ch * 8);                      \
      }                                                                                                                 \
    } else {                                                                                                            \
      _Pragma("unroll") for (int j = 0; j < 4; ++j) {                                                                   \
        const int c = j >> 1, id = tid + 256 * (j & 1), dv = id >> 3, ch = id & 7;                                      \
        ld[4 + j] = *(const u32x4*)(VT + vbase + (long)((hx * 2 + c) * 64 + dv) * Lk + (KT) * 64 + ch * 8);             \
      }                                                                                                                 \
      ld[NLD - 1] = *(const u32x4*)(KR + (kr0 + (tid >> 2)) * 32 + (tid & 3) * 8);                                      \
    }                                                                                                                   \
  }
#define ATT_SWRITE()                                                                                                    \
  {                                                                                                                     \
    _Pragma("unroll") for (int j = 0; j < 4; ++j) {                                                                     \
      const int c = j >> 1, id = tid + 256 * (j & 1), key = id >> 3, ch = id & 7;                                       \
      *(u32x4*)(smem + (c ? L_K1 : L_K0) + key * LST + ch * 8) = ld[j];                                                 \
    }                                                                                                                   \
    if (!MLA) {                                                                                                         \
      _Pragma("unroll") for (int i = 0; i < 4; ++i) {                                                                   \
        const int id = tid + 256 * i, dv = id >> 3, ch = id & 7;                                                        \
        *(u32x4*)(smem + L_V0 + dv * LST + ch * 8) = ld[4 + i];                                                         \
      }                                                                                                                 \
    } else {                                                                                                            \
      _Pragma("unroll") for (int j = 0; j < 4; ++j) {                                                                   \
        const int c = j >> 1, id = tid + 256 * (j & 1), dv = id >> 3, ch = id & 7;                                      \
        *(u32x4*)(smem + (c ? L_V1 : L_V0) + dv * LST + ch * 8) = ld[4 + j];                                            \
      }                                                                                                                 \
      *(u32x4*)(smem + L_KR + (tid >> 2) * 40 + (tid & 3) * 8) = ld[NLD - 1];                                           \
    }                                                                                                                   \
  }
    ATT_GLOAD(0)
    const bf16_t* sK = smem + (wp ? L_K1 : L_K0);
    const bf16_t* sV = smem + ((MLA && wp) ? L_V1 : L_V0);
    for (int kt = 0; kt < ntiles; ++kt) {
      __syncthreads();
      ATT_SWRITE()
      __syncthreads();
      if (kt + 1 < ntiles) ATT_GLOAD(kt + 1)
      f32x16 st[2];
#pragma unroll
      for (int mt = 0; mt < 2; ++mt) {
#pragma unroll
        for (int i = 0; i < 16; ++i) st[mt][i] = 0.f;
#pragma unroll
        for (int ks = 0; ks < NKS; ++ks) {
          bf16x8 a;
          if (ks < 4) a = *(const bf16x8*)(sK + (mt * 32 + r) * LST + ks * 16 + 8 * hh);
          else a = *(const bf16x8*)(smem + L_KR + (mt * 32 + r) * 40 + (ks - 4) * 16 + 8 * hh);
          st[mt] = MFMA(a, qf[ks], st[mt]);
        }
      }
      float mloc = st[0][0];
#pragma unroll
      for (int i = 1; i < 16; ++i) mloc = fmaxf(mloc, st[0][i]);
#pragma unroll
      for (int i = 0; i < 16; ++i) mloc = fmaxf(mloc, st[1][i]);
      mloc = fmaxf(mloc, __shfl_xor(mloc, 32));
      const bool need = mloc > m_run + 8.f;
      if (__any(need)) {
        const float mnew = need ? mloc : m_run;
        const float alpha = __builtin_amdgcn_exp2f(m_run - mnew);
        m_run = mnew;
        l_run *= alpha;
#pragma unroll
        for (int d = 0; d < NDT; ++d)
#pragma unroll
          for (int i = 0; i < 16; ++i) O[d][i] *= alpha;
      }
      float ps = 0.f;
#pragma unroll
      for (int mt = 0; mt < 2; ++mt)
#pragma unroll
        for (int i = 0; i < 16; ++i) { const float e = __builtin_amdgcn_exp2f(st[mt][i] - m_run); st[mt][i] = e; ps += e; }
      l_run += ps;
#pragma unroll
      for (int k2 = 0; k2 < 4; ++k2) {
        const bf16x8 pf = pack8(st[k2 >> 1], k2 & 1);
#pragma unroll
        for (int d = 0; d < NDT; ++d) {
          const bf16x8 va = *(const bf16x8*)(sV + (d * 32 + r) * LST + 16 * k2 + 8 * hh);
          O[d] = MFMA(va, pf, O[d]);
        }
      }
    }
    const float ltot = l_run + __shfl_xor(l_run, 32);
    const float linv = 1.f / ltot;
    const long orow = (long)(qrow0 + wq * 32 + r);
    if (MLA) {
#pragma unroll
      for (int d = 0; d < NDT; ++d)
#pragma unroll
        for (int g = 0; g < 4; ++g) {
          uint2 o = {pack2(O[d][4 * g] * linv, O[d][4 * g + 1] * linv), pack2(O[d][4 * g + 2] * linv, O[d][4 * g + 3] * linv)};
          *(uint2*)(OB + orow * 1024 + (hx * 2 + wp) * 64 + d * 32 + 8 * g + 4 * hh) = o;
        }
    } else {
      float* xs = (float*)smem;
      __syncthreads();
      if (wp == 1) {
#pragma unroll
        for (int d = 0; d < NDT; ++d)
#pragma unroll
          for (int i = 0; i < 16; ++i) xs[(wq * 64 + d * 16 + i) * 64 + lane] = O[d][i] * linv;
      }
      __syncthreads();
      if (wp == 0) {
        float ss = 0.f;
#pragma unroll
        for (int d = 0; d < NDT; ++d)
#pragma unroll
          for (int i = 0; i < 16; ++i) {
            const float o = O[d][i] * linv - lam * xs[(wq * 64 + d * 16 + i) * 64 + lane];
            O[d][i] = o; ss += o * o;
          }
        ss += __shfl_xor(ss, 32);
        const float rinv = rsqrtf(ss * (1.f / 128.f) + NORM_EPS) * (1.f - LAMBDA_INIT);
#pragma unroll
        for (int d = 0; d < NDT; ++d)
#pragma unroll
          for (int g = 0; g < 4; ++g) {
            const int dv = d * 32 + 8 * g + 4 * hh;
            const float4 gs4 = *(const float4*)(gsub + dv);
            uint2 o = {pack2(O[d][4 * g] * rinv * gs4.x, O[d][4 * g + 1] * rinv * gs4.y), pack2(O[d][4 * g + 2] * rinv * gs4.z, O[d][4 * g + 3] * rinv * gs4.w)};
            *(uint2*)(OB + orow * 1024 + hx * 128 + dv) = o;
          }
      }
    }
  }
  }
}


#define XB_TMO      128
#define XB_XCNT(j)  (256  + 64 * (j))
#define XB_XSUB(j)  (1280 + 64 * (j))
#define XB_XGEN(j)  (2304 + 64 * (j))
#define XB_TOP      3328
#define XB_TOPGEN   3392
#define XCD_BAR_WORDS 3456
#define XB_SPIN_CAP (1u << 22)
#define LAS __attribute__((address_space(3)))
DI unsigned xb_ld(unsigned* p) { return __hip_atomic_load(p, __ATOMIC_RELAXED, __HIP_MEMORY_SCOPE_AGENT); }
DI unsigned xb_add(unsigned* p, unsigned v) { return __hip_atomic_fetch_add(p, v, __ATOMIC_RELAXED, __HIP_MEMORY_SCOPE_AGENT); }
DI unsigned xb_xcc_id() { return (unsigned)__builtin_amdgcn_s_getreg((3 << 11) | 20) & 0xFu; }
#define XB_SPIN(cond, bar) do { unsigned _sp = 0; while (cond) { __builtin_amdgcn_s_sleep(1); \
    if ((++_sp & 255u) == 0u) { if (xb_ld(&(bar)[XB_TMO])) break; if (_sp > XB_SPIN_CAP) { atomicAdd(&(bar)[XB_TMO], 1u); break; } } } } while (0)
struct XcdBarrier { unsigned* bar; unsigned x; volatile LAS unsigned* st; };
DI XcdBarrier xcd_barrier_post(unsigned* bar, volatile LAS unsigned* st) {
  XcdBarrier b; b.bar = bar; b.x = xb_xcc_id(); b.st = st;
  if (threadIdx.x == 0) (void)xb_add(&bar[XB_XCNT(b.x)], 1u);
  return b;
}
DI void xcd_barrier_complete(unsigned* bar, unsigned x, unsigned& nloc, unsigned& nx) {
  const unsigned G = gridDim.x * gridDim.y * gridDim.z;
  unsigned sum, cnt, mine, sp = 0u;
  for (;;) {
    sum = 0u; cnt = 0u; mine = 0u;
#pragma unroll
    for (unsigned j = 0; j < 16; ++j) { const unsigned c = xb_ld(&bar[XB_XCNT(j)]); sum += c; cnt += (c > 0u) ? 1u : 0u; mine = (j == x) ? c : mine; }
    if (sum == G) break;
    __builtin_amdgcn_s_sleep(1);
    if ((++sp & 255u) == 0u) { if (xb_ld(&bar[XB_TMO])) break; if (sp > XB_SPIN_CAP) { atomicAdd(&bar[XB_TMO], 1u); break; } }
  }
  nloc = mine > 0u ? mine : 1u; nx = cnt > 0u ? cnt : 1u;
}
DI void xcd_barrier(const XcdBarrier& b) {
  asm volatile("s_waitcnt vmcnt(0)" ::: "memory");
  __syncthreads();
  if (threadIdx.x == 0) {
    unsigned* bar = b.bar;
    __builtin_amdgcn_s_waitcnt(0);
    unsigned nloc = b.st[0], nx = b.st[1];
    if (nloc == 0u) { xcd_barrier_complete(bar, b.x, nloc, nx); b.st[0] = nloc; b.st[1] = nx; }
    const unsigned old = xb_add(&bar[XB_XSUB(b.x)], 1u);
    const unsigned gen = old / nloc;
    if (old + 1u == (gen + 1u) * nloc) {
      __builtin_amdgcn_fence(__ATOMIC_RELEASE, "agent");
      asm volatile("s_waitcnt vmcnt(0)" ::: "memory");
      const unsigned og = xb_add(&bar[XB_TOP], 1u);
      const unsigned tg = og / nx;
      if (og + 1u == (tg + 1u) * nx) xb_add(&bar[XB_TOPGEN], 1u);
      else XB_SPIN(xb_ld(&bar[XB_TOPGEN]) == tg, bar);
      __builtin_amdgcn_fence(__ATOMIC_ACQUIRE, "agent");
      xb_add(&bar[XB_XGEN(b.x)], 1u);
      asm volatile("s_waitcnt vmcnt(0)" ::: "memory");
    } else {
      XB_SPIN(xb_ld(&bar[XB_XGEN(b.x)]) == gen, bar);
      __builtin_amdgcn_fence(__ATOMIC_ACQUIRE, "agent");
      asm volatile("s_waitcnt vmcnt(0)" ::: "memory");
    }
  }
  __syncthreads();
}

constexpr int NPH = 35;
__global__ void __launch_bounds__(256, 2) mk_forward(P p) {
  __shared__ __attribute__((aligned(16))) unsigned char smem_raw[73728];
  cg::grid_group grid = cg::this_grid();
  __shared__ uint4 xb_words;
  if (threadIdx.x == 0) xb_words = make_uint4(0u, 0u, 0u, 0u);
  __syncthreads();
  XcdBarrier xb;
  xb.bar = (unsigned*)(p.ws + W_CTRL); xb.x = 0; xb.st = (volatile LAS unsigned*)&xb_words;
  if (p.hi - p.lo > 1) xb = xcd_barrier_post((unsigned*)(p.ws + W_CTRL), (volatile LAS unsigned*)&xb_words);
  bf16_t* smem = (bf16_t*)smem_raw;
  float* smf = (float*)smem_raw;
  unsigned char* big = p.ws + W_BIG;
  int ph = 0;
#ifdef PROBE_DUP_UP
#define PROBE_UP(l) __syncthreads(); phase_mlp_up(p, smem, l)
#else
#define PROBE_UP(l)
#endif
#ifdef PROBE_DUP_ATTN
#define PROBE_AT(m) __syncthreads(); phase_attn<m>(p, smem)
#else
#define PROBE_AT(m)
#endif
#ifndef ONLY_PH
#define ONLY_PH -1
#endif
#ifndef DUPMASK
#define DUPMASK 0ull
#endif
#define PH(...) { if ((ONLY_PH < 0 || ph == ONLY_PH) && ph >= p.lo && ph < p.hi) { __VA_ARGS__; if ((DUPMASK >> ph) & 1ull) { __syncthreads(); __VA_ARGS__; } } ++ph; if (ph > p.lo && ph < p.hi) { if (ph == 1) grid.sync(); else xcd_barrier(xb); } }
  PH(phase0(p, smf))
  PH(phase1(p))
  PH(phase_modulate<1>(p, 0, 0))
  PH(phase_s5a(p, smem))
  PH(phase_s5_carry(p))
  PH(phase_s5b(p, smem))
  PH(phase_glu(p, smem))
  PH(phase_modulate<0>(p, 0, 1))
  PH(phase_mlp_up(p, smem, 0); PROBE_UP(0))
  PH(phase_mlp_down(p, smem, 0))
  PH(phase_modulate<0>(p, 1, 0))
  PH(phase_qkv(p, smem))
  PH(phase_attn<false>(p, smem); PROBE_AT(false))
  PH(phase_proj_resid(p, smem, (const bf16_t*)(big + B_OB), 1024, (const bf16_t*)(p.ws + W_DWO), 1))
  PH(phase_modulate<0>(p, 1, 1))
  PH(phase_mlp_up(p, smem, 1); PROBE_UP(1))
  PH(phase_mlp_down(p, smem, 1))
  PH(phase_modulate<0>(p, 2, 0))
  PH(phase_mla_down(p, smem))
  PH(phase_mla_norm(p))
  PH(phase_mla_up(p, smem))
  PH(phase_attn<true>(p, smem); PROBE_AT(true))
  PH(phase_proj_resid(p, smem, (const bf16_t*)(big + B_OBM), 1024, (const bf16_t*)(p.ws + W_MWO), 2))
  PH(phase_modulate<0>(p, 2, 1))
  PH(phase_mlp_up(p, smem, 2); PROBE_UP(2))
  PH(phase_mlp_down(p, smem, 2))
  PH(phase_modulate<0>(p, 3, 0))
  PH(phase_sgu_in(p, smem))
  PH(phase_sgu_norm(p, smf))
  PH(phase_sgu_spatial(p, smem))
  PH(phase_proj_resid(p, smem, (const bf16_t*)(big + B_G), 2048, (const bf16_t*)(p.ws + W_SOUT), 3))
  PH(phase_modulate<0>(p, 3, 1))
  PH(phase_mlp_up(p, smem, 3); PROBE_UP(3))
  PH(phase_mlp_down(p, smem, 3))
  PH(phase_final_norm(p))
#undef PH
}

extern "C" void kernel_launch(void* const* d_in, const int* in_sizes, int n_in, void* d_out, int out_size, void* d_ws, size_t ws_size,
                              hipStream_t stream) {
  static int grid_blocks = 0;
  if (!grid_blocks) {
    int dev = 0, cus = 0, per_cu = 0;
    hipGetDevice(&dev);
    hipDeviceGetAttribute(&cus, hipDeviceAttributeMultiprocessorCount, dev);
    hipOccupancyMaxActiveBlocksPerMultiprocessor(&per_cu, mk_forward, 256, 0);
    if (per_cu < 1) per_cu = 1;
    if (per_cu > 2) per_cu = 2;
    grid_blocks = cus * per_cu;
    if (ws_size < WS_NEED) fprintf(stderr, "kernel_launch: workspace too small: %zu < %zu\n", ws_size, (size_t)WS_NEED);
  }
  P p{};
  for (int i = 0; i < 47; ++i) p.in[i] = (const float*)d_in[i];
  p.out = (float*)d_out;
  p.ws = (unsigned char*)d_ws;
#if MK_SINGLE
  (void)hipMemsetAsync(d_ws, 0, 16384, stream);
  p.lo = 0; p.hi = NPH;
  void* args[] = {&p};
  hipError_t e = hipLaunchCooperativeKernel((void*)mk_forward, dim3(grid_blocks), dim3(256), args, 0, stream);
  if (e != hipSuccess) fprintf(stderr, "cooperative launch failed: %s (grid %d)\n", hipGetErrorString(e), grid_blocks);
#else
  for (int ph = 0; ph < NPH; ++ph) {
    p.lo = ph; p.hi = ph + 1;
    hipLaunchKernelGGL(mk_forward, dim3(grid_blocks), dim3(256), 0, stream, p);
  }
#endif
}
```

Before: 9.303 ms.

## Use atomic per-XCD dynamic work queues and overlap cache conversion with MLP GEMMs

Replaces static strided tile assignment in the GEMM runners, the S5, SGU and modulation phases with atomic-counter work queues kept per XCD partition. A block whose own partition is empty steals from the others. The fp32-to-bf16 conversion of the diff-attention K/V caches moves out of the QKV phase. It now runs as side jobs after each tile of layer-0 MLP up/down, with K given its own workspace region so the buffers do not alias. Also adds sched_barriers to separate prefetch loads from MFMA work, and makes the first phase boundary an XCD barrier instead of a grid sync. The atomics and extra __syncthreads on every pop add overhead in exchange for better load balance.

```diff
diff --git a/kernel.hip b/kernel.hip
--- a/kernel.hip
+++ b/kernel.hip
@@ -31,7 +31,7 @@
                  O_CKS = O_KRP + (size_t)NTP * 32, O_KRS = O_CKS + (size_t)NTS * 128, O_SGV = O_KRS + (size_t)NTS * 32;
 
 constexpr size_t W_CTRL = 0;
-constexpr size_t W_LAM = 16384;
+constexpr size_t W_LAM = 32768;
 constexpr size_t W_MODP = W_LAM + 256;
 constexpr size_t W_MOD = W_MODP + 8ull * 20 * 24576 * 4;
 constexpr size_t W_AP = W_MOD + 20ull * 24576 * 4;
@@ -56,11 +56,11 @@
 constexpr size_t W_BIG = W_H + (size_t)NT * 1024 * 2;
 constexpr size_t B_HG = 0, B_SLOC = 94371840ull, B_Z = 115343360ull;
 constexpr size_t B_ACT = 0;
-constexpr size_t B_QB = 0, B_KB = 69206016ull, B_VTD = 272629760ull, B_OB = 476053504ull;
+constexpr size_t B_QB = 0, B_KB = 545259520ull, B_VTD = 272629760ull, B_OB = 476053504ull;
 constexpr size_t B_RAW = 0, B_CQ = 51904512ull, B_OBM = 0, B_CKV = 69206016ull, B_KR = 94633984ull, B_QM = 100990976ull,
                  B_KN = 204800000ull, B_VTM = 408223744ull;
 constexpr size_t B_U = 0, B_VRAW = 138412032ull, B_VTS = 276824064ull, B_G = 415236096ull;
-constexpr size_t WS_NEED = W_BIG + 611647488ull;
+constexpr size_t WS_NEED = W_BIG + 748683264ull;
 
 struct P {
   const float* in[47];
@@ -98,6 +98,28 @@
   return v;
 }
 
+DI unsigned xcc_id_() { return (unsigned)__builtin_amdgcn_s_getreg((3 << 11) | 20) & 0xFu; }
+struct DynQ {
+  unsigned* ctr; int G, per, nq, items, x0, pass, x;
+};
+DI DynQ dynq_init(const P& p, int qid, int items) {
+  DynQ q; q.ctr = (unsigned*)(p.ws + W_CTRL) + 4096 + qid * 64; q.G = gridDim.x; q.nq = ((q.G & 7) == 0) ? 8 : 1; q.per = q.G / q.nq;
+  q.items = items; q.x0 = (int)(xcc_id_() & 7u) % q.nq; q.pass = 0; q.x = q.x0; return q;
+}
+DI int dynq_pop(DynQ& q, int* s_slot) {
+  for (;;) {
+    if (q.pass >= q.nq) return -1;
+    if (threadIdx.x == 0) *s_slot = (int)atomicAdd(&q.ctr[q.x * 8], 1u);
+    __syncthreads();
+    const int j = *s_slot;
+    __syncthreads();
+    const int it = (j / q.per) * q.G + q.x * q.per + (j % q.per);
+    if (it < q.items) return it;
+    ++q.pass; q.x = (q.x0 + q.pass) % q.nq;
+  }
+}
+
+
 constexpr int LST = 72;
 template <class AF, class BF, class EPI>
 DI void gemm_tile(bf16_t* smem, AF af, BF bf, int nkt, EPI epi) {
@@ -113,16 +135,16 @@
 #pragma unroll
       for (int i = 0; i < 16; ++i) acc[a][b][i] = 0.f;
   const int lr = tid >> 3, lc = (tid & 7) * 8;
-  uint4 ra[4], rb[4];
+  u32x4 ra[4], rb[4];
 #pragma unroll
   for (int i = 0; i < 4; ++i) {
-    ra[i] = *(const uint4*)(af(lr + 32 * i, 0) + lc);
-    rb[i] = *(const uint4*)(bf(lr + 32 * i, 0) + lc);
+    ra[i] = *(const u32x4*)(af(lr + 32 * i, 0) + lc);
+    rb[i] = *(const u32x4*)(bf(lr + 32 * i, 0) + lc);
   }
 #pragma unroll
   for (int i = 0; i < 4; ++i) {
-    *(uint4*)(sA + (lr + 32 * i) * LST + lc) = ra[i];
-    *(uint4*)(sB + (lr + 32 * i) * LST + lc) = rb[i];
+    *(u32x4*)(sA + (lr + 32 * i) * LST + lc) = ra[i];
+    *(u32x4*)(sB + (lr + 32 * i) * LST + lc) = rb[i];
   }
   __syncthreads();
   for (int kt = 0; kt < nkt; ++kt) {
@@ -130,10 +152,11 @@
     if (more) {
 #pragma unroll
       for (int i = 0; i < 4; ++i) {
-        ra[i] = *(const uint4*)(af(lr + 32 * i, kt + 1) + lc);
-        rb[i] = *(const uint4*)(bf(lr + 32 * i, kt + 1) + lc);
-      }
-    }
+        ra[i] = *(const u32x4*)(af(lr + 32 * i, kt + 1) + lc);
+        rb[i] = *(const u32x4*)(bf(lr + 32 * i, kt + 1) + lc);
+      }
+    }
+    __builtin_amdgcn_sched_barrier(0);
     const bf16_t* pa = sA + (kt & 1) * 128 * LST + (wm * 64 + r) * LST + h * 8;
     const bf16_t* pb = sB + (kt & 1) * 128 * LST + (wn * 64 + r) * LST + h * 8;
 #pragma unroll
@@ -151,8 +174,8 @@
       const int nb = ((kt + 1) & 1) * 128 * LST;
 #pragma unroll
       for (int i = 0; i < 4; ++i) {
-        *(uint4*)(sA + nb + (lr + 32 * i) * LST + lc) = ra[i];
-        *(uint4*)(sB + nb + (lr + 32 * i) * LST + lc) = rb[i];
+        *(u32x4*)(sA + nb + (lr + 32 * i) * LST + lc) = ra[i];
+        *(u32x4*)(sB + nb + (lr + 32 * i) * LST + lc) = rb[i];
       }
     }
     __syncthreads();
@@ -166,6 +189,40 @@
       epi(wm * 64 + mi * 32 + 8 * g + 4 * h, wn * 64 + r, v0, v1);
       __builtin_amdgcn_sched_barrier(0);
     }
+}
+
+
+DI int vperm_key(int key) { const int q = (key >> 2) & 3; const int q2 = ((q & 1) << 1) | (q >> 1); return (key & ~15) | (q2 << 2); }
+
+DI void conv_k_slice(const P& p, long t0, int n) {
+  const float* ck = p.in[6];
+  bf16_t* Kb = (bf16_t*)(p.ws + W_BIG + B_KB);
+  for (int i = 0; i < n; ++i) {
+    const long idx = t0 + (long)i * 256 + threadIdx.x;
+    if (idx < 16l * 4096 * 128) {
+      const long rowc = idx >> 7; const int c8 = (int)(idx & 127) * 8;
+      const int b = (int)(rowc >> 12), jk = (int)(rowc & 4095);
+      const float4 a = *(const float4*)(ck + rowc * 1024 + c8), bq = *(const float4*)(ck + rowc * 1024 + c8 + 4);
+      uint4 o = {pack2(a.x, a.y), pack2(a.z, a.w), pack2(bq.x, bq.y), pack2(bq.z, bq.w)};
+      *(uint4*)(Kb + ((long)NTP + (long)b * SLK + jk) * 1024 + c8) = o;
+    }
+  }
+}
+DI void conv_v_slice(const P& p, long t0, int n) {
+  const float* cv = p.in[7];
+  bf16_t* VT = (bf16_t*)(p.ws + W_BIG + B_VTD);
+  for (int i = 0; i < n; ++i) {
+    const long idx = t0 + (long)i * 256 + threadIdx.x;
+    if (idx < 16l * 512 * 1024) {
+      const int hd = (int)(idx & 1023); const long t = idx >> 10;
+      const int kg = (int)(t & 511), b = (int)(t >> 9);
+      const float* src = cv + ((long)b * 4096 + kg * 8) * 1024 + hd;
+      const float v0 = src[0], v1 = src[1024], v2 = src[2048], v3 = src[3072], v4 = src[4096], v5 = src[5120], v6 = src[6144], v7 = src[7168];
+      bf16_t* vd = VT + 4l * 1024 * 8192 + (long)b * 1024 * SLK + (long)hd * SLK;
+      *(uint2*)(vd + vperm_key(kg * 8)) = make_uint2(pack2(v0, v1), pack2(v2, v3));
+      *(uint2*)(vd + vperm_key(kg * 8 + 4)) = make_uint2(pack2(v4, v5), pack2(v6, v7));
+    }
+  }
 }
 
 
@@ -204,6 +261,7 @@
 #pragma unroll
       for (int i = 0; i < 4; ++i) rg[8 + i] = *(const u32x4*)(Bb + (offb + i * stb));
     }
+    __builtin_amdgcn_sched_barrier(0);
     const bf16_t* pa = sA + (wm * 128 + r) * LST + h * 8;
     const bf16_t* pb = sB + (wn * 64 + r) * LST + h * 8;
 #pragma unroll
@@ -231,7 +289,7 @@
 }
 
 template <bool SPLIT, class EPI>
-DI void run_gemm256(bf16_t* smem, const bf16_t* A, int lda, const bf16_t* B, int ldb, int mtiles, int ntiles, int nkt, EPI epi) {
+DI void run_gemm256(const P& p, int qid, bf16_t* smem, const bf16_t* A, int lda, const bf16_t* B, int ldb, int mtiles, int ntiles, int nkt, EPI epi, int sidejob = 0) {
   const int T = mtiles * ntiles, G = gridDim.x;
   int full = T, S = 1;
   if (SPLIT) {
@@ -243,8 +301,11 @@
     }
   }
   const int items = full + (T - full) * S;
-  const int vb = ((G & 7) == 0) ? (int)((blockIdx.x & 7) * (G >> 3) + (blockIdx.x >> 3)) : (int)blockIdx.x;
-  for (int it = vb; it < items; it += G) {
+  __shared__ int s_git;
+  DynQ dq = dynq_init(p, qid, items);
+  for (;;) {
+    const int it = dynq_pop(dq, &s_git);
+    if (it < 0) break;
     int t = it, k0 = 0, nk = nkt; bool part = false;
     if (it >= full) { const int j = it - full; t = full + j / S; nk = nkt / S; k0 = (j % S) * nk; part = (S > 1); }
     const int mt = t / ntiles, nt = t % ntiles;
@@ -252,6 +313,8 @@
     const bf16_t* b0 = B + (long)nt * 128 * ldb + k0 * 64;
     gemm_tile256(smem, a0, lda, b0, ldb, nk,
                  [=](int row0, int col, float4 v0, float4 v1) { epi(mt * 256 + row0, nt * 128 + col, v0, v1, part); });
+    if (sidejob == 1) conv_k_slice(p, (long)it * 2048, 8);
+    else if (sidejob == 2 && it < 1024) conv_v_slice(p, (long)it * 8192, 32);
   }
 }
 
@@ -279,12 +342,11 @@
   const int gt = blockIdx.x * 256 + threadIdx.x, gs = gridDim.x * 256;
   {
     float* modp = (float*)(ws + W_MODP);
-#ifndef REP_M
-#define REP_M 1
-#endif
-#pragma unroll 1
-    for (int rep = 0; rep < REP_M; ++rep)
-    for (int it = blockIdx.x; it < 768; it += gridDim.x) {
+    __shared__ int s_qmp;
+    DynQ dq = dynq_init(p, 24, 768);
+    for (;;) {
+      const int it = dynq_pop(dq, &s_qmp);
+      if (it < 0) break;
       const int kc = it / 96, ch = it % 96;
       __syncthreads();
       for (int e = threadIdx.x; e < 20 * 128; e += 256) {
@@ -538,7 +600,11 @@
   const bf16_t* HG = (const bf16_t*)(p.ws + W_BIG + B_HG);
   const bf16_t* ME = (const bf16_t*)(p.ws + W_MEND);
   float* sloc = (float*)(p.ws + W_BIG + B_SLOC);
-  for (int t = blockIdx.x; t < 64 * 5; t += gridDim.x) {
+  __shared__ int s_q5a;
+  DynQ dq = dynq_init(p, 23, 64 * 5);
+  for (;;) {
+    const int t = dynq_pop(dq, &s_q5a);
+    if (t < 0) break;
     const int g = t / 5, mi = t % 5;
     const bf16_t* a0 = HG + (long)(g * 640 + mi * 128) * 1152;
     const bf16_t* b0 = ME + (long)g * 128 * 1024;
@@ -559,8 +625,12 @@
   const bf16_t* E = (const bf16_t*)(p.ws + W_E);
   const bf16_t* CH = (const bf16_t*)(p.ws + W_CH);
   bf16_t* Z = (bf16_t*)(p.ws + W_BIG + B_Z);
-  for (int t = blockIdx.x; t < 64 * 5 * 8; t += gridDim.x) {
-    const int g = t / 40, mi = (t % 40) >> 3, j = 7 - (t & 7);
+  __shared__ int s_q5b;
+  DynQ dq = dynq_init(p, 20, 64 * 5 * 8);
+  for (;;) {
+    const int t = dynq_pop(dq, &s_q5b);
+    if (t < 0) break;
+    const int j = 7 - t / 320, g = (t % 320) / 5, mi = t % 5;
     const int nE = 2 * j + 2;
     const bf16_t* a0 = HG + (long)(g * 640 + mi * 128) * 1152;
     const bf16_t* e0 = E + (long)g * 16 * 2048;
@@ -588,10 +658,12 @@
 }
 
 template <class EPI>
-DI void run_gemm(bf16_t* smem, const bf16_t* A, int lda, const bf16_t* B, int ldb, int mtiles, int ntiles, int nkt, EPI epi) {
-  const int G_ = gridDim.x;
-  const int vb_ = ((G_ & 7) == 0) ? (int)((blockIdx.x & 7) * (G_ >> 3) + (blockIdx.x >> 3)) : (int)blockIdx.x;
-  for (int t = vb_; t < mtiles * ntiles; t += G_) {
+DI void run_gemm(const P& p, int qid, bf16_t* smem, const bf16_t* A, int lda, const bf16_t* B, int ldb, int mtiles, int ntiles, int nkt, EPI epi) {
+  __shared__ int s_git2;
+  DynQ dq = dynq_init(p, qid, mtiles * ntiles);
+  for (;;) {
+    const int t = dynq_pop(dq, &s_git2);
+    if (t < 0) break;
     const int mt = t / ntiles, nt = t % ntiles;
     const bf16_t* a0 = A + (long)mt * 128 * lda;
     const bf16_t* b0 = B + (long)nt * 128 * ldb;
@@ -622,7 +694,7 @@
 
 DI void phase_glu(const P& p, bf16_t* smem) {
   const float* gate = mod_ptr(p, 0, 2);
-  run_gemm256<false>(smem, (const bf16_t*)(p.ws + W_BIG + B_Z), 1024, (const bf16_t*)(p.ws + W_GLU), 1024, 132, 16, 16,
+  run_gemm256<false>(p, 12, smem, (const bf16_t*)(p.ws + W_BIG + B_Z), 1024, (const bf16_t*)(p.ws + W_GLU), 1024, 132, 16, 16,
            [=](int row0, int col, float4 v0, float4 v1, bool) {
              const int oc = (col >> 6) * 32 + (col & 31);
              const float g0 = 1.f + gate[(long)batch_of(row0) * 24576 + oc];
@@ -636,7 +708,7 @@
 
 DI void phase_mlp_up(const P& p, bf16_t* smem, int layer) {
   bf16_t* act = (bf16_t*)(p.ws + W_BIG + B_ACT);
-  run_gemm256<false>(smem, (const bf16_t*)(p.ws + W_H), 1024, (const bf16_t*)(p.ws + W_WUP) + (long)layer * 4096 * 1024, 1024, 132, 32, 16,
+  run_gemm256<false>(p, layer, smem, (const bf16_t*)(p.ws + W_H), 1024, (const bf16_t*)(p.ws + W_WUP) + (long)layer * 4096 * 1024, 1024, 132, 32, 16,
            [=](int row0, int col, float4 v0, float4 v1, bool) {
 #pragma unroll
              for (int j = 0; j < 4; ++j) {
@@ -644,21 +716,20 @@
                act[(long)(row0 + j) * 4096 + col] = f2bf(a * a);
                act[(long)(row0 + j) * 4096 + col + 32] = f2bf(b * b);
              }
-           });
+           }, layer == 0 ? 1 : 0);
 }
 
 DI void phase_mlp_down(const P& p, bf16_t* smem, int layer) {
   const float* gate = mod_ptr(p, layer, 5);
-  run_gemm256<true>(smem, (const bf16_t*)(p.ws + W_BIG + B_ACT), 4096, (const bf16_t*)(p.ws + W_WDN) + (long)layer * 1024 * 4096, 4096, 132, 8, 64,
-           [=](int row0, int col, float4 v0, float4 v1, bool part) { resid_add(p, gate, row0, col, v0, v1, part); });
+  run_gemm256<true>(p, 4 + layer, smem, (const bf16_t*)(p.ws + W_BIG + B_ACT), 4096, (const bf16_t*)(p.ws + W_WDN) + (long)layer * 1024 * 4096, 4096, 132, 8, 64,
+           [=](int row0, int col, float4 v0, float4 v1, bool part) { resid_add(p, gate, row0, col, v0, v1, part); }, layer == 0 ? 2 : 0);
 }
 
 DI void phase_proj_resid(const P& p, bf16_t* smem, const bf16_t* A, int K, const bf16_t* B, int layer) {
   const float* gate = mod_ptr(p, layer, 2);
-  run_gemm256<true>(smem, A, K, B, K, 132, 8, K / 64, [=](int row0, int col, float4 v0, float4 v1, bool part) { resid_add(p, gate, row0, col, v0, v1, part); });
-}
-
-DI int vperm_key(int key) { const int q = (key >> 2) & 3; const int q2 = ((q & 1) << 1) | (q >> 1); return (key & ~15) | (q2 << 2); }
+  run_gemm256<true>(p, 8 + layer, smem, A, K, B, K, 132, 8, K / 64, [=](int row0, int col, float4 v0, float4 v1, bool part) { resid_add(p, gate, row0, col, v0, v1, part); });
+}
+
 DI void store_t4(bf16_t* dst, float4 v) { *(uint2*)dst = make_uint2(pack2(v.x, v.y), pack2(v.z, v.w)); }
 
 DI void phase_qkv(const P& p, bf16_t* smem) {
@@ -667,7 +738,7 @@
   bf16_t* Kb = (bf16_t*)(big + B_KB);
   bf16_t* VT = (bf16_t*)(big + B_VTD);
   const float qscale = 0.125f * L2E;
-  run_gemm(smem, (const bf16_t*)(p.ws + W_H), 1024, (const bf16_t*)(p.ws + W_QKV), 1024, 264, 24, 16,
+  run_gemm(p, 14, smem, (const bf16_t*)(p.ws + W_H), 1024, (const bf16_t*)(p.ws + W_QKV), 1024, 264, 24, 16,
            [=](int row0, int col, float4 v0, float4 v1) {
              const int region = col >> 10;
              if (region < 2) {
@@ -707,33 +778,13 @@
                store_t4(VT + base + (long)(vc + 32) * Lk + vperm_key(key), v1);
              }
            });
-  {
-    const float* ck = p.in[6]; const float* cv = p.in[7];
-    const long gt = (long)blockIdx.x * 256 + threadIdx.x, gs = (long)gridDim.x * 256;
-    for (long idx = gt; idx < 16l * 4096 * 128; idx += gs) {
-      const long rowc = idx >> 7; const int c8 = (int)(idx & 127) * 8;
-      const int b = (int)(rowc >> 12), jk = (int)(rowc & 4095);
-      const float4 a = *(const float4*)(ck + rowc * 1024 + c8), bq = *(const float4*)(ck + rowc * 1024 + c8 + 4);
-      uint4 o = {pack2(a.x, a.y), pack2(a.z, a.w), pack2(bq.x, bq.y), pack2(bq.z, bq.w)};
-      *(uint4*)(Kb + ((long)NTP + (long)b * SLK + jk) * 1024 + c8) = o;
-    }
-    for (long idx = gt; idx < 16l * 512 * 1024; idx += gs) {
-      const int hd = (int)(idx & 1023); const long t = idx >> 10;
-      const int kg = (int)(t & 511), b = (int)(t >> 9);
-      const float* src = cv + ((long)b * 4096 + kg * 8) * 1024 + hd;
-      const float v0 = src[0], v1 = src[1024], v2 = src[2048], v3 = src[3072], v4 = src[4096], v5 = src[5120], v6 = src[6144], v7 = src[7168];
-      bf16_t* vd = VT + 4l * 1024 * 8192 + (long)b * 1024 * SLK + (long)hd * SLK;
-      *(uint2*)(vd + vperm_key(kg * 8)) = make_uint2(pack2(v0, v1), pack2(v2, v3));
-      *(uint2*)(vd + vperm_key(kg * 8 + 4)) = make_uint2(pack2(v4, v5), pack2(v6, v7));
-    }
-  }
 }
 
 DI void phase_mla_down(const P& p, bf16_t* smem) {
   unsigned char* big = p.ws + W_BIG;
   float* raw = (float*)(big + B_RAW);
   bf16_t* KR = (bf16_t*)(big + B_KR);
-  run_gemm(smem, (const bf16_t*)(p.ws + W_H), 1024, (const bf16_t*)(p.ws + W_MD), 1024, 264, 4, 16,
+  run_gemm(p, 16, smem, (const bf16_t*)(p.ws + W_H), 1024, (const bf16_t*)(p.ws + W_MD), 1024, 264, 4, 16,
            [=](int row0, int col, float4 v0, float4 v1) {
              if (col < 384) {
 #pragma unroll
@@ -808,7 +859,7 @@
   bf16_t* KN = (bf16_t*)(big + B_KN);
   bf16_t* VT = (bf16_t*)(big + B_VTM);
   const float qscale = 0.10206207261596577f * L2E;
-  run_gemm(smem, (const bf16_t*)(big + B_CQ), 256, (const bf16_t*)(p.ws + W_MUQ), 256, 264, 12, 4,
+  run_gemm(p, 17, smem, (const bf16_t*)(big + B_CQ), 256, (const bf16_t*)(p.ws + W_MUQ), 256, 264, 12, 4,
            [=](int row0, int col, float4 v0, float4 v1) {
              if (col < 1024) {
                const int o = (col >> 6) * 96 + (col & 63);
@@ -832,7 +883,7 @@
                }
              }
            });
-  run_gemm(smem, (const bf16_t*)(big + B_CKV), 128, (const bf16_t*)(p.ws + W_MUKV), 128, 776, 16, 2,
+  run_gemm(p, 18, smem, (const bf16_t*)(big + B_CKV), 128, (const bf16_t*)(p.ws + W_MUKV), 128, 776, 16, 2,
            [=](int row0, int col, float4 v0, float4 v1) {
              if (col < 1024) {
 #pragma unroll
@@ -855,7 +906,7 @@
   unsigned char* big = p.ws + W_BIG;
   bf16_t* U = (bf16_t*)(big + B_U);
   bf16_t* VR = (bf16_t*)(big + B_VRAW);
-  run_gemm256<false>(smem, (const bf16_t*)(p.ws + W_H), 1024, (const bf16_t*)(p.ws + W_SIN), 1024, 132, 32, 16,
+  run_gemm256<false>(p, 13, smem, (const bf16_t*)(p.ws + W_H), 1024, (const bf16_t*)(p.ws + W_SIN), 1024, 132, 32, 16,
            [=](int row0, int col, float4 v0, float4 v1, bool) {
              bf16_t* dst = (col < 2048) ? U + col : VR + (col - 2048);
 #pragma unroll
@@ -872,7 +923,11 @@
   bf16_t* VTS = (bf16_t*)(big + B_VTS);
   const float* gv = p.in[43];
   const int lane = threadIdx.x & 63, wave = threadIdx.x >> 6;
-  for (int itq = blockIdx.x; itq < 528 * 4; itq += gridDim.x) {
+  __shared__ int s_qsn;
+  DynQ dq = dynq_init(p, 22, 528 * 4);
+  for (;;) {
+    const int itq = dynq_pop(dq, &s_qsn);
+    if (itq < 0) break;
     const int c64 = itq >> 2, qd = itq & 3;
     __syncthreads();
     for (int s = wave; s < 64; s += 4) {
@@ -922,7 +977,11 @@
   const bf16_t* VTS = (const bf16_t*)(big + B_VTS);
   bf16_t* G = (bf16_t*)(big + B_G);
   const float* bs = p.in[45];
-  for (int t = blockIdx.x; t < 264 * 16; t += gridDim.x) {
+  __shared__ int s_qsp;
+  DynQ dq = dynq_init(p, 21, 264 * 16);
+  for (;;) {
+    const int t = dynq_pop(dq, &s_qsp);
+    if (t < 0) break;
     const int mt = t >> 4, g = (t >> 1) & 7, dt = t & 1;
     const bf16_t* a0 = (const bf16_t*)(p.ws + (mt < 256 ? W_WS1 : W_WS2)) + g * 128 * 128;
     const bf16_t* b0 = VTS + ((long)mt * 2 * 2048 + g * 256 + dt * 128) * 64;
@@ -1069,6 +1128,7 @@
       ATT_SWRITE()
       __syncthreads();
       if (kt + 1 < ntiles) ATT_GLOAD(kt + 1)
+      __builtin_amdgcn_sched_barrier(0);
       f32x16 st[2];
 #pragma unroll
       for (int mt = 0; mt < 2; ++mt) {
@@ -1255,7 +1315,7 @@
 #ifndef DUPMASK
 #define DUPMASK 0ull
 #endif
-#define PH(...) { if ((ONLY_PH < 0 || ph == ONLY_PH) && ph >= p.lo && ph < p.hi) { __VA_ARGS__; if ((DUPMASK >> ph) & 1ull) { __syncthreads(); __VA_ARGS__; } } ++ph; if (ph > p.lo && ph < p.hi) { if (ph == 1) grid.sync(); else xcd_barrier(xb); } }
+#define PH(...) { if ((ONLY_PH < 0 || ph == ONLY_PH) && ph >= p.lo && ph < p.hi) { __VA_ARGS__; if ((DUPMASK >> ph) & 1ull) { __syncthreads(); __VA_ARGS__; } } ++ph; if (ph > p.lo && ph < p.hi) { if (p.hi < 0) grid.sync(); else xcd_barrier(xb); } }
   PH(phase0(p, smf))
   PH(phase1(p))
   PH(phase_modulate<1>(p, 0, 0))
@@ -1312,7 +1372,7 @@
   p.out = (float*)d_out;
   p.ws = (unsigned char*)d_ws;
 #if MK_SINGLE
-  (void)hipMemsetAsync(d_ws, 0, 16384, stream);
+  (void)hipMemsetAsync(d_ws, 0, 32768, stream);
   p.lo = 0; p.hi = NPH;
   void* args[] = {&p};
   hipError_t e = hipLaunchCooperativeKernel((void*)mk_forward, dim3(grid_blocks), dim3(256), args, 0, stream);
```

Result: no change. 9.176 ms (-1.4%).
